# Optimization experiments

Measured on AMD Instinct MI355X. Metric: run time of the kernel, lower is better.

## Reference

```python
"""Hybrid decoder layer with Hymba-style parallel head groups.

Each layer computes
  h  = x + W_out [ SWA-GQA-sink(ALiBi) | MLA(decoupled rope) | memory cross-attn ](RMSNorm(x))
  out = h + SwiGLU(RMSNorm(h))
All three head groups read one combined input projection of the same normalised input.
Inputs : x (BATCH, SEQ, D_MODEL) f32, mem (BATCH, 256, D_MODEL) f32, positions (BATCH, SEQ) int32,
         plus per-layer parameters stacked on a leading DEPTH axis.
Output : (BATCH, SEQ, D_MODEL).
"""
import jax
import jax.numpy as jnp
from jax import lax
import numpy as np


D_MODEL = 2048
BATCH = 4
SEQ = 4096
DEPTH = 1

MEM_LEN = 256
BLOCK = 128
EPS = 1e-6
NEG_INF = -1e30

SWA_Q_HEADS = 16
SWA_KV_HEADS = 2
SWA_HEAD_DIM = 64
WINDOW = 128

MLA_HEADS = 4
MLA_Q_RANK = 512
MLA_KV_RANK = 512
MLA_NOPE_DIM = 128
MLA_ROPE_DIM = 64
MLA_V_DIM = 128
ROPE_THETA = 10000.0

MEM_HEADS = 4
MEM_HEAD_DIM = 128

MIX_WIDTH = SWA_Q_HEADS * SWA_HEAD_DIM + MLA_HEADS * MLA_V_DIM + MEM_HEADS * MEM_HEAD_DIM
IN_SIZES = (SWA_Q_HEADS * SWA_HEAD_DIM, SWA_KV_HEADS * SWA_HEAD_DIM, SWA_KV_HEADS * SWA_HEAD_DIM,
            MLA_Q_RANK, MLA_KV_RANK, MLA_ROPE_DIM, MEM_HEADS * MEM_HEAD_DIM)
IN_WIDTH = sum(IN_SIZES)
IN_SPLITS = tuple(int(v) for v in np.cumsum(IN_SIZES)[:-1])

D_FF = ((8 * D_MODEL + 3 * 256 - 1) // (3 * 256)) * 256


def rms_norm(x, g):
    xf = x.astype(jnp.float32)
    y = xf * lax.rsqrt(jnp.mean(xf * xf, axis=-1, keepdims=True) + EPS)
    return (y * g.astype(jnp.float32)).astype(x.dtype)


def alibi_slopes(n):
    return 2.0 ** (-8.0 * jnp.arange(1, n + 1, dtype=jnp.float32) / n)


def apply_rope(x, cos, sin):
    x1, x2 = jnp.split(x.astype(jnp.float32), 2, axis=-1)
    return jnp.concatenate([x1 * cos - x2 * sin, x1 * sin + x2 * cos], axis=-1).astype(x.dtype)


def swa_sink_attention(q, k, v, pos, sinks):
    b, s, _, d = q.shape
    nb = s // BLOCK
    g = SWA_Q_HEADS // SWA_KV_HEADS
    qb = q.reshape(b, nb, BLOCK, SWA_KV_HEADS, g, d)

    def with_prev(t):
        tb = t.reshape((b, nb, BLOCK) + t.shape[2:])
        prev = jnp.concatenate([jnp.zeros_like(tb[:, :1]), tb[:, :-1]], axis=1)
        return jnp.concatenate([prev, tb], axis=2)

    kb, vb, pk = with_prev(k), with_prev(v), with_prev(pos)
    pq = pos.reshape(b, nb, BLOCK)
    scores = jnp.einsum('bnqhgd,bnkhd->bnhgqk', qb, kb,
                        preferred_element_type=jnp.float32) * (d ** -0.5)
    dist = jnp.abs(pq[:, :, :, None] - pk[:, :, None, :]).astype(jnp.float32)
    slopes = alibi_slopes(SWA_Q_HEADS).reshape(SWA_KV_HEADS, g)
    scores = scores - slopes[None, None, :, :, None, None] * dist[:, :, None, None]
    qi = jnp.arange(BLOCK)[:, None] + BLOCK
    ki = jnp.arange(2 * BLOCK)[None, :]
    band = (ki <= qi) & (qi - ki < WINDOW)
    not_first = jnp.arange(nb)[:, None, None] > 0
    valid = band[None] & (not_first | (ki >= BLOCK)[None])
    scores = jnp.where(valid[None, :, None, None], scores, NEG_INF)
    sink = sinks.astype(jnp.float32).reshape(SWA_KV_HEADS, g)[None, None, :, :, None, None]
    m = jnp.maximum(jnp.max(scores, axis=-1, keepdims=True), sink)
    p = jnp.exp(scores - m)
    p = p / (jnp.sum(p, axis=-1, keepdims=True) + jnp.exp(sink - m))
    out = jnp.einsum('bnhgqk,bnkhd->bnqhgd', p.astype(v.dtype), vb)
    return out.reshape(b, s, SWA_Q_HEADS * d)


def mla_causal_attention(q_nope, q_rope, k_nope, k_rope, v):
    b, s, h, _ = q_nope.shape
    nb = s // BLOCK
    scale = (MLA_NOPE_DIM + MLA_ROPE_DIM) ** -0.5
    k_idx = jnp.arange(s)

    def to_blocks(t):
        return jnp.moveaxis(t.reshape((b, nb, BLOCK) + t.shape[2:]), 1, 0)

    def one_block(args):
        qn, qr, i = args
        sc = (jnp.einsum('bqhd,bkhd->bhqk', qn, k_nope, preferred_element_type=jnp.float32)
              + jnp.einsum('bqhd,bkd->bhqk', qr, k_rope, preferred_element_type=jnp.float32)) * scale
        q_idx = i * BLOCK + jnp.arange(BLOCK)
        sc = jnp.where(k_idx[None, :] <= q_idx[:, None], sc, NEG_INF)
        p = jax.nn.softmax(sc, axis=-1).astype(v.dtype)
        return jnp.einsum('bhqk,bkhd->bqhd', p, v)

    out = lax.map(one_block, (to_blocks(q_nope), to_blocks(q_rope), jnp.arange(nb)))
    return jnp.moveaxis(out, 0, 1).reshape(b, s, h * MLA_V_DIM)


def memory_cross_attention(q, k, v):
    b, s, h, d = q.shape
    sc = jnp.einsum('bshd,bmhd->bhsm', q, k, preferred_element_type=jnp.float32) * (d ** -0.5)
    p = jax.nn.softmax(sc, axis=-1).astype(v.dtype)
    return jnp.einsum('bhsm,bmhd->bshd', p, v).reshape(b, s, h * d)


def setup_inputs(seed: int = 0) -> dict:
    key = jax.random.key(seed)
    ks = iter(jax.random.split(key, 32))

    def nrm(shape, fan_in):
        return jax.random.normal(next(ks), shape, jnp.float32) * (fan_in ** -0.5)

    def gain(n):
        return 1.0 + 0.02 * jax.random.normal(next(ks), (DEPTH, n), jnp.float32)

    x = jax.random.normal(next(ks), (BATCH, SEQ, D_MODEL), jnp.float32)
    mem = jax.random.normal(next(ks), (BATCH, MEM_LEN, D_MODEL), jnp.float32)
    offsets = jax.random.randint(next(ks), (BATCH, 1), 0, 1024, dtype=jnp.int32)
    positions = offsets + jnp.arange(SEQ, dtype=jnp.int32)[None, :]
    return {
        "x": x,
        "mem": mem,
        "positions": positions,
        "attn_norm_g": gain(D_MODEL),
        "w_in": nrm((DEPTH, D_MODEL, IN_WIDTH), D_MODEL),
        "swa_q_norm_g": gain(SWA_HEAD_DIM),
        "swa_k_norm_g": gain(SWA_HEAD_DIM),
        "swa_sinks": 0.5 * jax.random.normal(next(ks), (DEPTH, SWA_Q_HEADS), jnp.float32),
        "mla_cq_norm_g": gain(MLA_Q_RANK),
        "mla_ckv_norm_g": gain(MLA_KV_RANK),
        "w_uq": nrm((DEPTH, MLA_Q_RANK, MLA_HEADS * (MLA_NOPE_DIM + MLA_ROPE_DIM)), MLA_Q_RANK),
        "w_ukv": nrm((DEPTH, MLA_KV_RANK, MLA_HEADS * (MLA_NOPE_DIM + MLA_V_DIM)), MLA_KV_RANK),
        "mla_qn_norm_g": gain(MLA_NOPE_DIM),
        "mla_qr_norm_g": gain(MLA_ROPE_DIM),
        "mla_kn_norm_g": gain(MLA_NOPE_DIM),
        "mla_kr_norm_g": gain(MLA_ROPE_DIM),
        "mem_norm_g": gain(D_MODEL),
        "w_mem_kv": nrm((DEPTH, D_MODEL, 2 * MEM_HEADS * MEM_HEAD_DIM), D_MODEL),
        "mem_q_norm_g": gain(MEM_HEAD_DIM),
        "mem_k_norm_g": gain(MEM_HEAD_DIM),
        "w_out": nrm((DEPTH, MIX_WIDTH, D_MODEL), MIX_WIDTH),
        "ffn_norm_g": gain(D_MODEL),
        "w_gate": nrm((DEPTH, D_MODEL, D_FF), D_MODEL),
        "w_up": nrm((DEPTH, D_MODEL, D_FF), D_MODEL),
        "w_down": nrm((DEPTH, D_FF, D_MODEL), D_FF),
    }


def reference(x, mem, positions, attn_norm_g, w_in, swa_q_norm_g, swa_k_norm_g, swa_sinks,
              mla_cq_norm_g, mla_ckv_norm_g, w_uq, w_ukv, mla_qn_norm_g, mla_qr_norm_g,
              mla_kn_norm_g, mla_kr_norm_g, mem_norm_g, w_mem_kv, mem_q_norm_g, mem_k_norm_g,
              w_out, ffn_norm_g, w_gate, w_up, w_down):
    b, s, _ = x.shape
    m_len = mem.shape[1]
    inv_freq = ROPE_THETA ** (-jnp.arange(0, MLA_ROPE_DIM, 2, dtype=jnp.float32) / MLA_ROPE_DIM)
    ang = positions.astype(jnp.float32)[..., None] * inv_freq
    cos, sin = jnp.cos(ang), jnp.sin(ang)
    h = x
    for l in range(DEPTH):
        hn = rms_norm(h, attn_norm_g[l])
        proj = hn @ w_in[l]
        q_a, k_a, v_a, c_q, c_kv, k_r, q_m = jnp.split(proj, IN_SPLITS, axis=-1)

        q_a = rms_norm(q_a.reshape(b, s, SWA_Q_HEADS, SWA_HEAD_DIM), swa_q_norm_g[l])
        k_a = rms_norm(k_a.reshape(b, s, SWA_KV_HEADS, SWA_HEAD_DIM), swa_k_norm_g[l])
        v_a = v_a.reshape(b, s, SWA_KV_HEADS, SWA_HEAD_DIM)
        y_a = swa_sink_attention(q_a, k_a, v_a, positions, swa_sinks[l])

        q_b = (rms_norm(c_q, mla_cq_norm_g[l]) @ w_uq[l]).reshape(
            b, s, MLA_HEADS, MLA_NOPE_DIM + MLA_ROPE_DIM)
        kv_b = (rms_norm(c_kv, mla_ckv_norm_g[l]) @ w_ukv[l]).reshape(
            b, s, MLA_HEADS, MLA_NOPE_DIM + MLA_V_DIM)
        q_nope = rms_norm(q_b[..., :MLA_NOPE_DIM], mla_qn_norm_g[l])
        q_rope = apply_rope(rms_norm(q_b[..., MLA_NOPE_DIM:], mla_qr_norm_g[l]),
                            cos[:, :, None], sin[:, :, None])
        k_nope = rms_norm(kv_b[..., :MLA_NOPE_DIM], mla_kn_norm_g[l])
        v_b = kv_b[..., MLA_NOPE_DIM:]
        k_rope = apply_rope(rms_norm(k_r, mla_kr_norm_g[l]), cos, sin)
        y_b = mla_causal_attention(q_nope, q_rope, k_nope, k_rope, v_b)

        q_m = rms_norm(q_m.reshape(b, s, MEM_HEADS, MEM_HEAD_DIM), mem_q_norm_g[l])
        kv_m = (rms_norm(mem, mem_norm_g[l]) @ w_mem_kv[l]).reshape(
            b, m_len, 2, MEM_HEADS, MEM_HEAD_DIM)
        k_m = rms_norm(kv_m[:, :, 0], mem_k_norm_g[l])
        v_m = kv_m[:, :, 1]
        y_m = memory_cross_attention(q_m, k_m, v_m)

        h = h + jnp.concatenate([y_a, y_b, y_m], axis=-1) @ w_out[l]

        fn = rms_norm(h, ffn_norm_g[l])
        h = h + (jax.nn.silu(fn @ w_gate[l]) * (fn @ w_up[l])) @ w_down[l]
    return h
```

## Files before the change

kernel.hip:

```cpp
#include <hip/hip_runtime.h>
#include <hip/hip_cooperative_groups.h>
#include <cstdio>
#include <cstdint>
namespace cg = cooperative_groups;

#ifndef N_LAUNCHES
#define N_LAUNCHES 1
#endif

#define LAS __attribute__((address_space(3)))
typedef unsigned short bf16_t;
typedef short bf16x8 __attribute__((ext_vector_type(8)));
typedef short s16x4 __attribute__((ext_vector_type(4)));
typedef float f32x4 __attribute__((ext_vector_type(4)));
typedef float f32x16 __attribute__((ext_vector_type(16)));
typedef unsigned u32x4 __attribute__((ext_vector_type(4)));
typedef unsigned u32x2 __attribute__((ext_vector_type(2)));
typedef float f32x2_t __attribute__((ext_vector_type(2)));
typedef __bf16 bf16x2_t __attribute__((ext_vector_type(2)));

constexpr int BATCH = 4, SEQ = 4096, MTOK = BATCH * SEQ, DM = 2048, MEML = 256, MMEM = BATCH * MEML;
constexpr int INW = 2880, INP = 3072, DFF = 5632;
constexpr int C_QA = 0, C_KA = 1024, C_VA = 1152, C_CQ = 1280, C_CKV = 1792, C_KR = 2304, C_QM = 2368;
constexpr int NQKV = 1792;
constexpr float EPS = 1e-6f;
constexpr float LOG2E = 1.4426950408889634f;
constexpr float QS_SWA = 0.125f * LOG2E;
constexpr float QS_MLA = 0.07216878364870322f * LOG2E;
constexpr float QS_MEM = 0.08838834764831845f * LOG2E;

constexpr size_t al256(size_t x) { return (x + 255) & ~(size_t)255; }
constexpr size_t WS_CTL = 0;
constexpr size_t WS_SSQ = 32768;
constexpr size_t CTL_ZERO_BYTES = WS_SSQ + (size_t)3 * MTOK * 4;
constexpr int CW_BAR = 4096;
constexpr size_t WS_XRMS = al256(WS_SSQ + (size_t)3 * MTOK * 4);
constexpr size_t WS_GINV = WS_XRMS + (size_t)MTOK * 4;
constexpr size_t WS_WIN = al256(WS_GINV + (size_t)DM * 4);
constexpr size_t WS_WUQKV = WS_WIN + (size_t)INP * DM * 2;
constexpr size_t WS_WMEM = WS_WUQKV + (size_t)NQKV * 512 * 2;
constexpr size_t WS_WOUT = WS_WMEM + (size_t)1024 * DM * 2;
constexpr size_t WS_WGU = WS_WOUT + (size_t)DM * DM * 2;
constexpr size_t WS_WDN = WS_WGU + (size_t)2 * DFF * DM * 2;
constexpr size_t WS_XN = WS_WDN + (size_t)DM * DFF * 2;
constexpr size_t WS_Y = WS_XN + (size_t)MTOK * DM * 2;
constexpr size_t WS_MEMN = WS_Y + (size_t)MTOK * DM * 2;
constexpr size_t WS_KVM = WS_MEMN + (size_t)MMEM * INP * 2;
constexpr size_t WS_KVMP = WS_KVM + (size_t)MMEM * 1024 * 2;
constexpr size_t WS_BIG = WS_KVMP + (size_t)4 * MMEM * 1024 * 4;
constexpr size_t WS_PROJ = WS_BIG;
constexpr size_t WS_QKVB = WS_PROJ + (size_t)MTOK * INP * 2;
constexpr size_t WS_ACT = WS_BIG;
constexpr size_t WS_END1 = WS_QKVB + (size_t)MTOK * NQKV * 2, WS_END2 = WS_ACT + (size_t)MTOK * DFF * 2;
constexpr size_t WS_END = WS_END1 > WS_END2 ? WS_END1 : WS_END2;
static_assert(WS_END <= (size_t)512 * 1024 * 1024, "workspace map exceeds 512 MiB");

constexpr int RING_BYTES = 131072;
constexpr int MISC_OFF = RING_BYTES;
constexpr int LDS_BYTES = 147456;

__device__ __forceinline__ unsigned cvtpk(float lo, float hi) { f32x2_t v = {lo, hi}; bf16x2_t b = __builtin_convertvector(v, bf16x2_t); return __builtin_bit_cast(unsigned, b); }
__device__ __forceinline__ float bflo(unsigned w) { return __uint_as_float(w << 16); }
__device__ __forceinline__ float bfhi(unsigned w) { return __uint_as_float(w & 0xffff0000u); }
__device__ __forceinline__ float bf1(bf16_t v) { return __uint_as_float(((unsigned)v) << 16); }
__device__ __forceinline__ void unpack8(const u32x4 w, float (&f)[8]) {
    f[0] = bflo(w.x); f[1] = bfhi(w.x); f[2] = bflo(w.y); f[3] = bfhi(w.y); f[4] = bflo(w.z); f[5] = bfhi(w.z); f[6] = bflo(w.w); f[7] = bfhi(w.w); }
__device__ __forceinline__ u32x4 pack8(const float (&f)[8]) { u32x4 w; w.x = cvtpk(f[0], f[1]); w.y = cvtpk(f[2], f[3]); w.z = cvtpk(f[4], f[5]); w.w = cvtpk(f[6], f[7]); return w; }
template <int W> __device__ __forceinline__ float group_sum(float v) {
#pragma unroll
    for (int o = 1; o < W; o <<= 1) v += __shfl_xor(v, o);
    return v; }

__device__ __forceinline__ void rope_cs(int pos, int i, float& c, float& s) {
    const float inv = __builtin_amdgcn_exp2f(-(float)i * (13.287712379549449f / 32.0f));
    const float ang = (float)pos * inv;
    const float n = rintf(ang * 0.15915494309189535f);
    float r = fmaf(-n, 6.28125f, ang); r = fmaf(-n, 1.9353071795864769e-3f, r);
    const float rev = r * 0.15915494309189535f;
    s = __builtin_amdgcn_sinf(rev); c = __builtin_amdgcn_cosf(rev);
}


namespace pg8 {
constexpr int BM = 256, BK = 64, HALF = 128, HTB = HALF * BK * 2, STAGE_BYTES = 8 * HTB, NXCD = 8, WGM = 8;
__host__ __device__ __forceinline__ int lds_byte(int r, int c) { const int st = (r >> 4) * 2 + (c >> 5), rr = r & 15, cc = c & 31, ob = rr * 64 + cc * 2; return st * 1024 + (ob ^ (((ob >> 9) & 1) << 5)); }
__host__ __device__ __forceinline__ void stage_rc(int b, int& R, int& C) { const int st = b / 1024, sb = b % 1024, swz = sb ^ (((sb >> 9) & 1) << 5); R = (st >> 1) * 16 + swz / 64; C = (st & 1) * 32 + (swz % 64) / 2; }
__host__ __device__ __forceinline__ int perm32(int rho) { const int n = rho >> 4, i = rho & 15; return 8 * (i >> 2) + 4 * n + (i & 3); }

struct Unit { int pm, pn, kind, ks; };
struct Gemm { const bf16_t* A; const bf16_t* Bt; int lda, ldb, K, a_split_pn, a_split_off; };

struct StaticOrder {
    int nM, nN, nwg, G, c;
    __device__ void init(int M, int N, int G_, int c_) { nM = M / BM; nN = N / BM; nwg = nM * nN; G = G_; c = c_; }
    __device__ bool next(int i, Unit& u) const {
        const long L = (long)i * G + c; if (L >= nwg) return false;
        int wgid = (int)L; { const int q = nwg / NXCD, r = nwg % NXCD, xcd = wgid % NXCD, off = wgid / NXCD; wgid = (xcd < r ? xcd * (q + 1) : r * (q + 1) + (xcd - r) * q) + off; }
        const int nig = WGM * nN, gid = wgid / nig, fm = gid * WGM, gsz = (nM - fm) < WGM ? (nM - fm) : WGM;
        u.pm = fm + ((wgid % nig) % gsz); u.pn = (wgid % nig) / gsz; u.kind = 0; u.ks = 0; return true;
    }
    __device__ __forceinline__ void ptrs(const Gemm& g, const Unit& u, const char*& a, const char*& b) const {
        a = (const char*)g.A + (size_t)u.pm * (BM * 2) * g.lda + (u.pn >= g.a_split_pn ? (size_t)g.a_split_off * 2 : (size_t)0);
        b = (const char*)g.Bt + (size_t)u.pn * (BM * 2) * g.ldb;
    }
};
struct UpMemOrder {
    StaticOrder base; const bf16_t* memn; const bf16_t* wmems;
    __device__ void init(int M, int N, int G_, int c_, const bf16_t* memn_, const bf16_t* wmems_) { base.init(M, N, G_, c_); memn = memn_; wmems = wmems_; }
    __device__ bool next(int i, Unit& u) const {
        if (base.next(i, u)) return true;
        const long L = (long)i * base.G + base.c - base.nwg; if (L >= 64) return false;
        const int q = (int)L, tile = q >> 2; u.kind = 1; u.ks = q & 3; u.pm = tile >> 2; u.pn = tile & 3; return true;
    }
    __device__ __forceinline__ void ptrs(const Gemm& g, const Unit& u, const char*& a, const char*& b) const {
        if (u.kind == 0) { base.ptrs(g, u, a, b); return; }
        a = (const char*)memn + ((size_t)u.pm * BM * g.lda + (size_t)u.ks * 512) * 2;
        b = (const char*)wmems + ((size_t)u.ks * 1024 * 512 + (size_t)u.pn * BM * 512) * 2;
    }
};

struct EpiBf16 {
    static constexpr bool PERM = true; static constexpr int NPRE = 0;
    bf16_t* O; int ldc;
    __device__ __forceinline__ void operator()(const f32x4 (&acc)[2][2][4][2], const Unit& u, int wr, int wc, int fr, int fq) const {
        const int row0 = u.pm * BM + wr * 64 + fr, col0 = u.pn * BM + wc * 32 + 8 * fq;
#pragma unroll
        for (int ai = 0; ai < 2; ++ai)
#pragma unroll
            for (int m = 0; m < 4; ++m) { bf16_t* rowp = O + (size_t)(row0 + ai * HALF + m * 16) * ldc + col0;
#pragma unroll
                for (int bj = 0; bj < 2; ++bj) { const f32x4 v0 = acc[ai][bj][m][0], v1 = acc[ai][bj][m][1];
                    u32x4 w; w.x = cvtpk(v0[0], v0[1]); w.y = cvtpk(v0[2], v0[3]); w.z = cvtpk(v1[0], v1[1]); w.w = cvtpk(v1[2], v1[3]);
                    *(u32x4*)(rowp + bj * HALF) = w; } }
    }
};
struct EpiInProj {
    static constexpr bool PERM = true; static constexpr int NPRE = 0;
    bf16_t* O; float* ssq_cq; float* ssq_ckv; const float* g_ka; const float* g_kr; const int* positions;
    __device__ __forceinline__ void operator()(const f32x4 (&acc)[2][2][4][2], const Unit& u, int wr, int wc, int fr, int fq) const {
        const int row0 = u.pm * BM + wr * 64 + fr;
        const int pn = u.pn;
        if (pn == 4 || pn == 9) {
            const int cbase = pn * BM + 64 * wc + 8 * fq;
            const bool norm = (pn == 4) ? (wc < 2) : (wc == 0);
            const float* gg = (pn == 4) ? g_ka : g_kr;
            float gv[2][8];
#pragma unroll
            for (int bj = 0; bj < 2; ++bj)
#pragma unroll
                for (int i = 0; i < 8; ++i) gv[bj][i] = norm ? gg[32 * bj + 8 * fq + i] : 1.0f;
#pragma unroll
            for (int ai = 0; ai < 2; ++ai)
#pragma unroll
                for (int m = 0; m < 4; ++m) { const int row = row0 + ai * HALF + m * 16;
                    float v[2][8];
#pragma unroll
                    for (int bj = 0; bj < 2; ++bj)
#pragma unroll
                        for (int n = 0; n < 2; ++n)
#pragma unroll
                            for (int e = 0; e < 4; ++e) v[bj][4 * n + e] = acc[ai][bj][m][n][e];
                    {
                        float ss = 0.f;
#pragma unroll
                        for (int bj = 0; bj < 2; ++bj)
#pragma unroll
                            for (int i = 0; i < 8; ++i) ss += v[bj][i] * v[bj][i];
                        ss += __shfl_xor(ss, 16); ss += __shfl_xor(ss, 32);
                        const float rstd = norm ? __builtin_amdgcn_rsqf(ss * (1.0f / 64) + EPS) : 1.0f;
#pragma unroll
                        for (int bj = 0; bj < 2; ++bj)
#pragma unroll
                            for (int i = 0; i < 8; ++i) v[bj][i] *= rstd * gv[bj][i];
                        const bool rope = norm && (pn == 9);
                        const int pos = positions[row];
#pragma unroll
                        for (int i = 0; i < 8; ++i) { float c_, s_; rope_cs(pos, 8 * fq + i, c_, s_); if (!rope) { c_ = 1.0f; s_ = 0.0f; } const float x1 = v[0][i], x2 = v[1][i]; v[0][i] = x1 * c_ - x2 * s_; v[1][i] = x1 * s_ + x2 * c_; }
                    }
#pragma unroll
                    for (int bj = 0; bj < 2; ++bj) *(u32x4*)(O + (size_t)row * INP + cbase + 32 * bj) = pack8(v[bj]);
                }
            return;
        }
        const int col0 = pn * BM + wc * 32 + 8 * fq;
        float* ssq = (pn == 5 || pn == 6) ? ssq_cq : ((pn == 7 || pn == 8) ? ssq_ckv : nullptr);
#pragma unroll
        for (int ai = 0; ai < 2; ++ai)
#pragma unroll
            for (int m = 0; m < 4; ++m) { const int row = row0 + ai * HALF + m * 16; bf16_t* rowp = O + (size_t)row * INP + col0; float s = 0.f;
#pragma unroll
                for (int bj = 0; bj < 2; ++bj) { const f32x4 v0 = acc[ai][bj][m][0], v1 = acc[ai][bj][m][1];
                    u32x4 w; w.x = cvtpk(v0[0], v0[1]); w.y = cvtpk(v0[2], v0[3]); w.z = cvtpk(v1[0], v1[1]); w.w = cvtpk(v1[2], v1[3]);
                    *(u32x4*)(rowp + bj * HALF) = w;
                    s += (v0[0] * v0[0] + v0[1] * v0[1]) + (v0[2] * v0[2] + v0[3] * v0[3]) + (v1[0] * v1[0] + v1[1] * v1[1]) + (v1[2] * v1[2] + v1[3] * v1[3]); }
                if (ssq) { s += __shfl_xor(s, 16); s += __shfl_xor(s, 32); if (fq == 0) atomicAdd(ssq + row, s); } }
    }
};
struct EpiUpProj {
    static constexpr bool PERM = true; static constexpr int NPRE = 0;
    bf16_t* O; const float* ssq_cq; const float* ssq_ckv; float* kvmp; LAS float* xch; const float* g_kn;
    __device__ __forceinline__ void operator()(const f32x4 (&acc)[2][2][4][2], const Unit& u, int wr, int wc, int fr, int fq) const {
        const int row0 = u.pm * BM + wr * 64 + fr, col0 = u.pn * BM + wc * 32 + 8 * fq;
        if (u.kind == 1) {
#pragma unroll
            for (int ai = 0; ai < 2; ++ai)
#pragma unroll
                for (int m = 0; m < 4; ++m) { float* rowp = kvmp + ((size_t)u.ks * MMEM + row0 + ai * HALF + m * 16) * 1024 + col0;
#pragma unroll
                    for (int bj = 0; bj < 2; ++bj) { *(f32x4*)(rowp + bj * HALF) = acc[ai][bj][m][0]; *(f32x4*)(rowp + bj * HALF + 4) = acc[ai][bj][m][1]; } }
            return;
        }
        const float* ssq = (u.pn < 3) ? ssq_cq : ssq_ckv;
        float rstd[2][4];
#pragma unroll
        for (int ai = 0; ai < 2; ++ai)
#pragma unroll
            for (int m = 0; m < 4; ++m) rstd[ai][m] = __builtin_amdgcn_rsqf(ssq[row0 + ai * HALF + m * 16] * (1.0f / 512) + EPS);
        if (u.pn >= 3) {
#pragma unroll
            for (int ai = 0; ai < 2; ++ai)
#pragma unroll
                for (int m = 0; m < 4; ++m) { const f32x4 a0 = acc[ai][0][m][0] * rstd[ai][m], a1 = acc[ai][0][m][1] * rstd[ai][m];
                    float s = (a0[0] * a0[0] + a0[1] * a0[1]) + (a0[2] * a0[2] + a0[3] * a0[3]) + (a1[0] * a1[0] + a1[1] * a1[1]) + (a1[2] * a1[2] + a1[3] * a1[3]);
                    s += __shfl_xor(s, 16); s += __shfl_xor(s, 32);
                    if (fq == 0) xch[(ai * HALF + wr * 64 + m * 16 + fr) * 4 + wc] = s; }
            asm volatile("s_waitcnt lgkmcnt(0)" ::: "memory"); __builtin_amdgcn_s_barrier(); asm volatile("" ::: "memory");
            float gk[8];
#pragma unroll
            for (int i = 0; i < 8; ++i) gk[i] = g_kn[32 * wc + 8 * fq + i];
#pragma unroll
            for (int ai = 0; ai < 2; ++ai)
#pragma unroll
                for (int m = 0; m < 4; ++m) { const int row = row0 + ai * HALF + m * 16; bf16_t* rowp = O + (size_t)row * NQKV + col0;
                    const f32x4 ps = *(const LAS f32x4*)(xch + (ai * HALF + wr * 64 + m * 16 + fr) * 4);
                    const float r2 = __builtin_amdgcn_rsqf(((ps[0] + ps[1]) + (ps[2] + ps[3])) * (1.0f / 128) + EPS) * rstd[ai][m];
                    { const f32x4 v0 = acc[ai][0][m][0] * r2, v1 = acc[ai][0][m][1] * r2;
                      u32x4 w; w.x = cvtpk(v0[0] * gk[0], v0[1] * gk[1]); w.y = cvtpk(v0[2] * gk[2], v0[3] * gk[3]); w.z = cvtpk(v1[0] * gk[4], v1[1] * gk[5]); w.w = cvtpk(v1[2] * gk[6], v1[3] * gk[7]);
                      *(u32x4*)(rowp) = w; }
                    { const f32x4 v0 = acc[ai][1][m][0] * rstd[ai][m], v1 = acc[ai][1][m][1] * rstd[ai][m];
                      u32x4 w; w.x = cvtpk(v0[0], v0[1]); w.y = cvtpk(v0[2], v0[3]); w.z = cvtpk(v1[0], v1[1]); w.w = cvtpk(v1[2], v1[3]);
                      *(u32x4*)(rowp + HALF) = w; } }
            return;
        }
#pragma unroll
        for (int ai = 0; ai < 2; ++ai)
#pragma unroll
            for (int m = 0; m < 4; ++m) { const int row = row0 + ai * HALF + m * 16; bf16_t* rowp = O + (size_t)row * NQKV + col0;
#pragma unroll
                for (int bj = 0; bj < 2; ++bj) { const f32x4 v0 = acc[ai][bj][m][0] * rstd[ai][m], v1 = acc[ai][bj][m][1] * rstd[ai][m];
                    u32x4 w; w.x = cvtpk(v0[0], v0[1]); w.y = cvtpk(v0[2], v0[3]); w.z = cvtpk(v1[0], v1[1]); w.w = cvtpk(v1[2], v1[3]);
                    *(u32x4*)(rowp + bj * HALF) = w; } }
    }
};
struct EpiOutProj {
    static constexpr bool PERM = true; static constexpr int NPRE = 0;
    const bf16_t* xn; const float* xrms; const float* ginv; bf16_t* hb; float* ssq;
    __device__ __forceinline__ void operator()(const f32x4 (&acc)[2][2][4][2], const Unit& u, int wr, int wc, int fr, int fq) const {
        const int row0 = u.pm * BM + wr * 64 + fr, col0 = u.pn * BM + wc * 32 + 8 * fq;
        f32x4 gi[2][2];
#pragma unroll
        for (int bj = 0; bj < 2; ++bj) { gi[bj][0] = *(const f32x4*)(ginv + col0 + bj * HALF); gi[bj][1] = *(const f32x4*)(ginv + col0 + bj * HALF + 4); }
#pragma unroll
        for (int ai = 0; ai < 2; ++ai) {
            u32x4 xv[4][2]; float rm[4];
#pragma unroll
            for (int m = 0; m < 4; ++m) { const int row = row0 + ai * HALF + m * 16; const size_t off = (size_t)row * DM + col0; rm[m] = xrms[row];
#pragma unroll
                for (int bj = 0; bj < 2; ++bj) xv[m][bj] = *(const u32x4*)(xn + off + bj * HALF); }
            asm volatile("" ::: "memory");
#pragma unroll
            for (int m = 0; m < 4; ++m) { const int row = row0 + ai * HALF + m * 16; const size_t off = (size_t)row * DM + col0; float s = 0.f;
#pragma unroll
                for (int bj = 0; bj < 2; ++bj) { const u32x4 xw = xv[m][bj]; const float r = rm[m];
                    f32x4 x0, x1; x0[0] = bflo(xw.x); x0[1] = bfhi(xw.x); x0[2] = bflo(xw.y); x0[3] = bfhi(xw.y); x1[0] = bflo(xw.z); x1[1] = bfhi(xw.z); x1[2] = bflo(xw.w); x1[3] = bfhi(xw.w);
                    const f32x4 h0 = x0 * (gi[bj][0] * r) + acc[ai][bj][m][0], h1 = x1 * (gi[bj][1] * r) + acc[ai][bj][m][1];
                    u32x4 w; w.x = cvtpk(h0[0], h0[1]); w.y = cvtpk(h0[2], h0[3]); w.z = cvtpk(h1[0], h1[1]); w.w = cvtpk(h1[2], h1[3]);
                    *(u32x4*)(hb + off + bj * HALF) = w;
                    s += (h0[0] * h0[0] + h0[1] * h0[1]) + (h0[2] * h0[2] + h0[3] * h0[3]) + (h1[0] * h1[0] + h1[1] * h1[1]) + (h1[2] * h1[2] + h1[3] * h1[3]); }
                s += __shfl_xor(s, 16); s += __shfl_xor(s, 32);
                if (fq == 0) atomicAdd(ssq + row, s); }
            asm volatile("" ::: "memory");
        }
    }
};
struct EpiSwiGLU {
    static constexpr bool PERM = true; static constexpr int NPRE = 8;
    bf16_t* act; const float* ssq;
    __device__ __forceinline__ void pre(float (&p)[8], const Unit& u, int wr, int wc, int fr, int fq) const {
        const int row0 = u.pm * BM + wr * 64 + fr;
#pragma unroll
        for (int ai = 0; ai < 2; ++ai)
#pragma unroll
            for (int m = 0; m < 4; ++m) p[ai * 4 + m] = ssq[row0 + ai * HALF + m * 16];
    }
    __device__ __forceinline__ void operator()(const f32x4 (&acc)[2][2][4][2], const Unit& u, int wr, int wc, int fr, int fq, const float (&p)[8]) const {
        const int row0 = u.pm * BM + wr * 64 + fr, col0 = u.pn * HALF + wc * 32 + 8 * fq;
        float sq[2][4];
#pragma unroll
        for (int ai = 0; ai < 2; ++ai)
#pragma unroll
            for (int m = 0; m < 4; ++m) sq[ai][m] = p[ai * 4 + m];
#pragma unroll
        for (int ai = 0; ai < 2; ++ai)
#pragma unroll
            for (int m = 0; m < 4; ++m) { const int row = row0 + ai * HALF + m * 16;
                const float rstd = __builtin_amdgcn_rsqf(sq[ai][m] * (1.0f / DM) + EPS);
                float a[8];
#pragma unroll
                for (int n = 0; n < 2; ++n)
#pragma unroll
                    for (int e = 0; e < 4; ++e) { const float g = acc[ai][0][m][n][e] * rstd, up = acc[ai][1][m][n][e] * rstd;
                        const float sg = g * __builtin_amdgcn_rcpf(1.0f + __builtin_amdgcn_exp2f(-g * LOG2E));
                        a[n * 4 + e] = sg * up; }
                *(u32x4*)(act + (size_t)row * DFF + col0) = pack8(a); }
    }
};
struct EpiDown {
    static constexpr bool PERM = true; static constexpr int NPRE = 0;
    float* out; const bf16_t* hb;
    __device__ __forceinline__ void operator()(const f32x4 (&acc)[2][2][4][2], const Unit& u, int wr, int wc, int fr, int fq) const {
        const int row0 = u.pm * BM + wr * 64 + fr, col0 = u.pn * BM + wc * 32 + 8 * fq;
        u32x4 hw[2][4][2];
#pragma unroll
        for (int ai = 0; ai < 2; ++ai)
#pragma unroll
            for (int m = 0; m < 4; ++m) { const size_t off = (size_t)(row0 + ai * HALF + m * 16) * DM + col0;
#pragma unroll
                for (int bj = 0; bj < 2; ++bj) hw[ai][m][bj] = *(const u32x4*)(hb + off + bj * HALF); }
        asm volatile("" ::: "memory");
#pragma unroll
        for (int ai = 0; ai < 2; ++ai)
#pragma unroll
            for (int m = 0; m < 4; ++m) { const size_t off = (size_t)(row0 + ai * HALF + m * 16) * DM + col0;
#pragma unroll
                for (int bj = 0; bj < 2; ++bj) { const u32x4 w = hw[ai][m][bj];
                    f32x4 h0, h1; h0[0] = bflo(w.x); h0[1] = bfhi(w.x); h0[2] = bflo(w.y); h0[3] = bfhi(w.y); h1[0] = bflo(w.z); h1[1] = bfhi(w.z); h1[2] = bflo(w.w); h1[3] = bfhi(w.w);
                    *(f32x4*)(out + off + bj * HALF) = h0 + acc[ai][bj][m][0]; *(f32x4*)(out + off + bj * HALF + 4) = h1 + acc[ai][bj][m][1]; } }
    }
};

template <class Epi, class Sched, bool ALIGN_EPI = true>
__device__ __forceinline__ void gemm_phase(LAS unsigned char* lds, const Gemm g, const Sched& S, const Epi& E) {
    const int tid = threadIdx.x, wid = __builtin_amdgcn_readfirstlane(tid >> 6), lane = tid & 63, wr = wid >> 2, wc = wid & 3, fr = lane & 15, fq = lane >> 4;
    const int K = g.K, nt = K / BK;
    unsigned voffA[2], voffB[2];
#pragma unroll
    for (int i = 0; i < 2; ++i) { int R, C; stage_rc(tid * 16 + i * 8192, R, C); const int Rb = Epi::PERM ? ((R & ~31) + perm32(R & 31)) : R;
        voffA[i] = (unsigned)(R * g.lda + C) * 2u; voffB[i] = (unsigned)(Rb * g.ldb + C) * 2u; }
    const size_t kstep = (size_t)(BK * 2);
    const size_t hstepA = (size_t)HALF * g.lda * 2, hstepB = (size_t)HALF * g.ldb * 2;
    const unsigned ldsw = (unsigned)wid * 1024u;
    const int aoff = lds_byte(wr * 64 + fr, fq * 8), boff = lds_byte(wc * 32 + fr, fq * 8);
#define PG8_SA(b, h) (((b) * 2 + (h)) * HTB)
#define PG8_SB(b, h) ((4 + (b) * 2 + (h)) * HTB)
#define PG8_STAGE(bufoff, gbase, voff) do { _Pragma("unroll") for (int _i = 0; _i < 2; ++_i) \
        __builtin_amdgcn_global_load_lds((const unsigned*)((const char*)(gbase) + (voff)[_i]), (LAS unsigned*)(lds + (bufoff) + ldsw + _i * 8192), 16, 0, 0); } while (0)
#define PG8_LDA(dst, b, h) do { _Pragma("unroll") for (int m = 0; m < 4; ++m) _Pragma("unroll") for (int k = 0; k < 2; ++k) dst[m][k] = *(const LAS bf16x8*)(lds + PG8_SA(b, h) + aoff + m * 2048 + k * 1024); } while (0)
#define PG8_LDB(dst, b, h) do { _Pragma("unroll") for (int n = 0; n < 2; ++n) _Pragma("unroll") for (int k = 0; k < 2; ++k) dst[n][k] = *(const LAS bf16x8*)(lds + PG8_SB(b, h) + boff + n * 2048 + k * 1024); } while (0)
#define PG8_MMA(ai, bj, At, Bt) do { __builtin_amdgcn_s_setprio(1); _Pragma("unroll") for (int m = 0; m < 4; ++m) _Pragma("unroll") for (int n = 0; n < 2; ++n) _Pragma("unroll") for (int k = 0; k < 2; ++k) \
        acc[ai][bj][m][n] = __builtin_amdgcn_mfma_f32_16x16x32_bf16(Bt[n][k], At[m][k], acc[ai][bj][m][n], 0, 0, 0); __builtin_amdgcn_s_setprio(0); } while (0)
#define PG8_WAIT_V(n) asm volatile("s_waitcnt vmcnt(" #n ")" ::: "memory")
#define PG8_WAIT_L(n) asm volatile("s_waitcnt lgkmcnt(" #n ")" ::: "memory")
#define PG8_BAR __builtin_amdgcn_s_barrier()
#define PG8_SCHED __builtin_amdgcn_sched_barrier(0)
    Unit cur, nxt; int ui = 0;
    if (!S.next(0, cur)) return;
    f32x4 acc[2][2][4][2];
#pragma unroll
    for (int a = 0; a < 2; ++a)
#pragma unroll
        for (int b = 0; b < 2; ++b)
#pragma unroll
            for (int m = 0; m < 4; ++m)
#pragma unroll
                for (int n = 0; n < 2; ++n) acc[a][b][m][n] = (f32x4){0.f, 0.f, 0.f, 0.f};
    bf16x8 At[4][2], B0[2][2], B1[2][2];
    float epf[Epi::NPRE > 0 ? Epi::NPRE : 1];
    const char* cA; const char* cB; S.ptrs(g, cur, cA, cB);
    PG8_STAGE(PG8_SB(0, 0), cB, voffB); PG8_STAGE(PG8_SB(0, 1), cB + hstepB, voffB); PG8_STAGE(PG8_SA(0, 0), cA, voffA); PG8_STAGE(PG8_SA(0, 1), cA + hstepA, voffA);
    if (wr == 1) PG8_BAR;
    PG8_WAIT_V(2); PG8_BAR;
    PG8_STAGE(PG8_SB(1, 0), cB + kstep, voffB); PG8_STAGE(PG8_SA(1, 0), cA + kstep, voffA); PG8_STAGE(PG8_SB(1, 1), cB + hstepB + kstep, voffB);
    PG8_WAIT_V(6); PG8_BAR;
    for (;;) {
        const bool has_next = S.next(ui + 1, nxt);
        const char* nA = cA; const char* nB = cB; if (has_next) S.ptrs(g, nxt, nA, nB);
        for (int t = 0; t < nt; t += 2) {
            const bool last = (t == nt - 2);
            if constexpr (Epi::NPRE > 0) { if (last) E.pre(epf, cur, wr, wc, fr, fq); }
            const char* a1 = cA + (size_t)(t + 1) * kstep;
            const char* a2 = last ? nA : cA + (size_t)(t + 2) * kstep; const char* b2 = last ? nB : cB + (size_t)(t + 2) * kstep;
            const char* a3 = a2 + kstep; const char* b3 = b2 + kstep;
            PG8_LDB(B0, 0, 0); PG8_LDB(B1, 0, 1); PG8_SCHED; PG8_LDA(At, 0, 0); PG8_STAGE(PG8_SA(1, 1), a1 + hstepA, voffA);
            PG8_WAIT_V(8); PG8_WAIT_L(0); PG8_BAR; PG8_MMA(0, 0, At, B0); PG8_MMA(0, 1, At, B1); PG8_BAR; PG8_SCHED;
            PG8_LDA(At, 0, 1); PG8_STAGE(PG8_SB(0, 0), b2, voffB); PG8_STAGE(PG8_SB(0, 1), b2 + hstepB, voffB); PG8_STAGE(PG8_SA(0, 0), a2, voffA);
            PG8_WAIT_V(8); PG8_WAIT_L(0); PG8_BAR; PG8_MMA(1, 0, At, B0); PG8_MMA(1, 1, At, B1); PG8_BAR; PG8_SCHED;
            PG8_LDB(B0, 1, 0); PG8_LDB(B1, 1, 1); PG8_SCHED; PG8_LDA(At, 1, 0); PG8_STAGE(PG8_SA(0, 1), a2 + hstepA, voffA);
            PG8_WAIT_V(8); PG8_WAIT_L(0); PG8_BAR; PG8_MMA(0, 0, At, B0); PG8_MMA(0, 1, At, B1); PG8_BAR; PG8_SCHED;
            PG8_LDA(At, 1, 1); PG8_STAGE(PG8_SB(1, 0), b3, voffB); PG8_STAGE(PG8_SB(1, 1), b3 + hstepB, voffB); PG8_STAGE(PG8_SA(1, 0), a3, voffA);
            PG8_WAIT_V(8); PG8_WAIT_L(0); PG8_BAR; PG8_MMA(1, 0, At, B0); PG8_MMA(1, 1, At, B1); PG8_BAR; PG8_SCHED;
        }
        if constexpr (ALIGN_EPI) { if (wr == 0) PG8_BAR; }
        if constexpr (Epi::NPRE > 0) E(acc, cur, wr, wc, fr, fq, epf); else E(acc, cur, wr, wc, fr, fq);
        if (!has_next) break;
#pragma unroll
        for (int a = 0; a < 2; ++a)
#pragma unroll
            for (int b = 0; b < 2; ++b)
#pragma unroll
                for (int m = 0; m < 4; ++m)
#pragma unroll
                    for (int n = 0; n < 2; ++n) acc[a][b][m][n] = (f32x4){0.f, 0.f, 0.f, 0.f};
        cur = nxt; cA = nA; cB = nB; ++ui;
        if constexpr (ALIGN_EPI) { if (wr == 1) PG8_BAR; }
    }
    PG8_WAIT_V(0);
    if constexpr (!ALIGN_EPI) { if (wr == 0) PG8_BAR; }
    PG8_BAR;
#undef PG8_SA
#undef PG8_SB
#undef PG8_STAGE
#undef PG8_LDA
#undef PG8_LDB
#undef PG8_MMA
#undef PG8_WAIT_V
#undef PG8_WAIT_L
#undef PG8_BAR
#undef PG8_SCHED
}
}


#define XB_TMO      128
#define XB_XCNT(j)  (256  + 64 * (j))
#define XB_XSUB(j)  (1280 + 64 * (j))
#define XB_XGEN(j)  (2304 + 64 * (j))
#define XB_TOP      3328
#define XB_TOPGEN   3392
#define XCD_BAR_WORDS 3456
#define XB_SPIN_CAP (1u << 18)
__device__ __forceinline__ unsigned xb_ld(unsigned* p)              { return __hip_atomic_load(p, __ATOMIC_RELAXED, __HIP_MEMORY_SCOPE_AGENT); }
__device__ __forceinline__ unsigned xb_add(unsigned* p, unsigned v) { return __hip_atomic_fetch_add(p, v, __ATOMIC_RELAXED, __HIP_MEMORY_SCOPE_AGENT); }
__device__ __forceinline__ unsigned xb_xcc_id() { return (unsigned)__builtin_amdgcn_s_getreg((3 << 11) | 20) & 0xFu; }
#define XB_SPIN(cond, bar) do { unsigned _sp = 0; while (cond) { __builtin_amdgcn_s_sleep(1); \
    if ((++_sp & 255u) == 0u) { if (xb_ld(&(bar)[XB_TMO])) break; if (_sp > XB_SPIN_CAP) { atomicAdd(&(bar)[XB_TMO], 1u); break; } } } } while (0)
struct XcdBarrier { unsigned* bar; unsigned x; volatile LAS unsigned* st; };
__device__ __forceinline__ XcdBarrier xcd_barrier_post(unsigned* bar, volatile LAS unsigned* st) {
    XcdBarrier b; b.bar = bar; b.x = xb_xcc_id(); b.st = st;
    if (threadIdx.x == 0) (void)xb_add(&bar[XB_XCNT(b.x)], 1u);
    return b;
}
__device__ __forceinline__ void xcd_barrier_complete(unsigned* bar, unsigned x, unsigned& nloc, unsigned& nx) {
    const unsigned G = gridDim.x * gridDim.y * gridDim.z;
    unsigned sum, cnt, mine, sp = 0u;
    for (;;) {
        sum = 0u; cnt = 0u; mine = 0u;
#pragma unroll
        for (unsigned j = 0; j < 16; ++j) { const unsigned c = xb_ld(&bar[XB_XCNT(j)]); sum += c; cnt += (c > 0u) ? 1u : 0u; mine = (j == x) ? c : mine; }
        if (sum == G) break;
        __builtin_amdgcn_s_sleep(1);
        if ((++sp & 255u) == 0u) { if (xb_ld(&bar[XB_TMO])) break; if (sp > XB_SPIN_CAP) { atomicAdd(&bar[XB_TMO], 1u); break; } }
    }
    nloc = mine > 0u ? mine : 1u; nx = cnt > 0u ? cnt : 1u;
}
__device__ __forceinline__ void xcd_barrier(const XcdBarrier& b) {
    asm volatile("s_waitcnt vmcnt(0)" ::: "memory");
    __syncthreads();
    if (threadIdx.x == 0) {
        unsigned* bar = b.bar;
        __builtin_amdgcn_s_waitcnt(0);
        unsigned nloc = b.st[0], nx = b.st[1];
        if (nloc == 0u) { xcd_barrier_complete(bar, b.x, nloc, nx); b.st[0] = nloc; b.st[1] = nx; }
        const unsigned old = xb_add(&bar[XB_XSUB(b.x)], 1u);
        const unsigned gen = old / nloc;
        if (old + 1u == (gen + 1u) * nloc) {
            __builtin_amdgcn_fence(__ATOMIC_RELEASE, "agent");
            asm volatile("s_waitcnt vmcnt(0)" ::: "memory");
            const unsigned og = xb_add(&bar[XB_TOP], 1u);
            const unsigned tg = og / nx;
            if (og + 1u == (tg + 1u) * nx) xb_add(&bar[XB_TOPGEN], 1u);
            else XB_SPIN(xb_ld(&bar[XB_TOPGEN]) == tg, bar);
            __builtin_amdgcn_fence(__ATOMIC_ACQUIRE, "agent");
            xb_add(&bar[XB_XGEN(b.x)], 1u);
            asm volatile("s_waitcnt vmcnt(0)" ::: "memory");
        } else {
            XB_SPIN(xb_ld(&bar[XB_XGEN(b.x)]) == gen, bar);
            __builtin_amdgcn_fence(__ATOMIC_ACQUIRE, "agent");
            asm volatile("s_waitcnt vmcnt(0)" ::: "memory");
        }
    }
    __syncthreads();
}

struct Args { const void* in[25]; float* out; unsigned char* ws; int lo, hi, att_lo, att_hi; };

__device__ __forceinline__ void p0_transpose_item(const float* W, int K, int N, bf16_t* WT, int mode, const float* kscale, LAS unsigned* scr, int item, int lane, int kslice = 0) {
    const int nblk = N / 64, kb = item / nblk, nb = item % nblk, k0 = 64 * kb, n0 = 64 * nb;
    const int lr = lane >> 4, lc = (lane & 15) * 4;
    f32x4 va[8], vb[8];
#pragma unroll
    for (int i = 0; i < 8; ++i) { const int kp = lr + 4 * i; const float* p = W + (size_t)(k0 + 2 * kp) * N + n0 + lc; va[i] = *(const f32x4*)p; vb[i] = *(const f32x4*)(p + N); }
#pragma unroll
    for (int i = 0; i < 8; ++i) { const int kp = lr + 4 * i;
        if (kscale) { const float s0 = kscale[k0 + 2 * kp], s1 = kscale[k0 + 2 * kp + 1]; va[i] = va[i] * s0; vb[i] = vb[i] * s1; }
        LAS unsigned* d = scr + kp * 65 + lc;
        d[0] = cvtpk(va[i].x, vb[i].x); d[1] = cvtpk(va[i].y, vb[i].y); d[2] = cvtpk(va[i].z, vb[i].z); d[3] = cvtpk(va[i].w, vb[i].w); }
    asm volatile("s_waitcnt lgkmcnt(0)" ::: "memory");
    const int c = lane & 7;
    const bool special = (mode == 3) && ((n0 >> 8) == 4 || (n0 >> 8) == 9);
    const int r0 = (mode == 0 || mode == 3) ? n0 : ((n0 >> 7) * 256 + (n0 & 127) + (mode == 2 ? 128 : 0));
#pragma unroll
    for (int j = 0; j < 8; ++j) { const int n = (lane >> 3) + 8 * j; const LAS unsigned* sp = scr + (4 * c) * 65 + n;
        u32x4 o; o.x = sp[0]; o.y = sp[65]; o.z = sp[130]; o.w = sp[195];
        const int row = special ? ((n0 & ~255) + 128 * (n >> 5) + 32 * ((n0 >> 6) & 3) + (n & 31)) : (r0 + n);
        if (kslice) *(u32x4*)(WT + (size_t)(k0 / kslice) * N * kslice + (size_t)row * kslice + (k0 % kslice) + 8 * c) = o;
        else *(u32x4*)(WT + (size_t)row * K + k0 + 8 * c) = o; }
    asm volatile("s_waitcnt lgkmcnt(0)" ::: "memory");
}
__device__ __forceinline__ void rms_row2_to_bf16(const float* xrow0, const float* xrow1, const float* g, bf16_t* orow0, bf16_t* orow1, int lane, float* rms0 = nullptr) {
    const f32x4* xa = (const f32x4*)xrow0 + lane; const f32x4* xb = (const f32x4*)xrow1 + lane; const f32x4* gr = (const f32x4*)g + lane;
    f32x4 va[8], vb[8]; float sa = 0.f, sb = 0.f;
#pragma unroll
    for (int j = 0; j < 8; ++j) { va[j] = xa[64 * j]; vb[j] = xb[64 * j]; }
#pragma unroll
    for (int j = 0; j < 8; ++j) { sa += (va[j].x * va[j].x + va[j].y * va[j].y) + (va[j].z * va[j].z + va[j].w * va[j].w); sb += (vb[j].x * vb[j].x + vb[j].y * vb[j].y) + (vb[j].z * vb[j].z + vb[j].w * vb[j].w); }
    const float qa = sqrtf(group_sum<64>(sa) * (1.0f / DM) + EPS), qb = sqrtf(group_sum<64>(sb) * (1.0f / DM) + EPS);
    const float ra = 1.0f / qa, rb = 1.0f / qb;
    if (rms0 && lane == 0) { rms0[0] = qa; rms0[1] = qb; }
    u32x2* oa = (u32x2*)orow0 + lane; u32x2* ob = (u32x2*)orow1 + lane;
#pragma unroll
    for (int j = 0; j < 8; ++j) { const f32x4 gg = gr[64 * j];
        u32x2 w; w.x = cvtpk(va[j].x * ra * gg.x, va[j].y * ra * gg.y); w.y = cvtpk(va[j].z * ra * gg.z, va[j].w * ra * gg.w); oa[64 * j] = w;
        u32x2 w2; w2.x = cvtpk(vb[j].x * rb * gg.x, vb[j].y * rb * gg.y); w2.y = cvtpk(vb[j].z * rb * gg.z, vb[j].w * rb * gg.w); ob[64 * j] = w2; }
}

constexpr int N_MLA_UNITS = 256, N_MEM_UNITS = 64, N_SWA_UNITS = 256, N_ATT_UNITS = N_MLA_UNITS + N_MEM_UNITS + N_SWA_UNITS;
constexpr int CV_OUT = (DM / 64) * (DM / 64), CV_G = (DM / 64) * (DFF / 64), CV_DN = (DFF / 64) * (DM / 64), CV_ITEMS = CV_OUT + 2 * CV_G + CV_DN, N_CONV_UNITS = CV_ITEMS / 8;
static_assert(CV_ITEMS % 8 == 0, "conversion items per unit");
constexpr int N_QUEUE_UNITS = N_ATT_UNITS + N_CONV_UNITS;
__device__ __forceinline__ int crow(int r, int hi) { return (r & 3) + 8 * (r >> 2) + 4 * hi; }


template <int S0, int NSEG> __device__ __forceinline__ float qseg_rstd(const bf16x8* qf, float qscale) {
    float ss = 0.f;
#pragma unroll
    for (int s = 0; s < NSEG; ++s) { float f[8]; unpack8(__builtin_bit_cast(u32x4, qf[S0 + s]), f);
#pragma unroll
        for (int j = 0; j < 8; ++j) ss += f[j] * f[j]; }
    ss += __shfl_xor(ss, 32);
    return 1.0f / sqrtf(ss * (1.0f / (16 * NSEG)) + EPS) * qscale;
}
__device__ __forceinline__ void qfrag_scale(const bf16x8 q, const float* g, float rstd, float (&f)[8]) {
    unpack8(__builtin_bit_cast(u32x4, q), f);
    const f32x4 g0 = *(const f32x4*)g, g1 = *(const f32x4*)(g + 4);
    f[0] *= rstd * g0[0]; f[1] *= rstd * g0[1]; f[2] *= rstd * g0[2]; f[3] *= rstd * g0[3];
    f[4] *= rstd * g1[0]; f[5] *= rstd * g1[1]; f[6] *= rstd * g1[2]; f[7] *= rstd * g1[3];
}
template <int S0, int NSEG> __device__ __forceinline__ void qseg_norm(bf16x8* qf, const float* g, float qscale, int hi) {
    const float rstd = qseg_rstd<S0, NSEG>(qf, qscale);
#pragma unroll
    for (int s = 0; s < NSEG; ++s) { float f[8]; qfrag_scale(qf[S0 + s], g + 16 * s + 8 * hi, rstd, f); qf[S0 + s] = __builtin_bit_cast(bf16x8, pack8(f)); }
}
__device__ __forceinline__ void at_glds16(const void* gsrc, unsigned lds_dst) { unsigned keep;
    asm volatile("s_mov_b32 %0, m0\n\ts_mov_b32 m0, %2\n\ts_nop 0\n\tglobal_load_lds_dwordx4 %1, off\n\ts_mov_b32 m0, %0" : "=&s"(keep) : "v"(gsrc), "s"(lds_dst) : "memory"); }
template <int N> __device__ __forceinline__ void at_wait_vm() { asm volatile("s_waitcnt vmcnt(%0)" :: "n"(N) : "memory"); }
template <int D0, int D1> __device__ __forceinline__ const char* at_ksrc3(const bf16_t* k0, int ld0, const bf16_t* k1, int ld1, int key0, int col0, unsigned ko0, unsigned ko1) {
    if constexpr (D1 == 0) { return (const char*)k0 + ((size_t)key0 * ld0 + col0) * 2 + ko0; }
    else { return (col0 < D0) ? ((const char*)k0 + ((size_t)key0 * ld0 + col0) * 2 + ko0) : ((const char*)k1 + ((size_t)key0 * ld1 + (col0 - D0)) * 2 + ko1); }
}
template <int D0, int D1> __device__ __forceinline__ const char* at_ksrc2(const bf16_t* k0, int ld0, const bf16_t* k1, int ld1, int t, int c, unsigned ko0, unsigned ko1) {
    if constexpr (D1 == 0) { return (const char*)k0 + ((size_t)t * 64 * ld0 + c * 8) * 2 + ko0; }
    else { return (c * 8 < D0) ? ((const char*)k0 + ((size_t)t * 64 * ld0 + c * 8) * 2 + ko0) : ((const char*)k1 + ((size_t)t * 64 * ld1 + (c * 8 - D0)) * 2 + ko1); }
}
template <int D0, int D1> __device__ __forceinline__ const bf16_t* at_ksrc(const bf16_t* k0, int ld0, const bf16_t* k1, int ld1, size_t key, int c) {
    if constexpr (D1 == 0) { return k0 + key * ld0 + c * 8; }
    else { return (c * 8 < D0) ? (k0 + key * ld0 + c * 8) : (k1 + key * ld1 + (c * 8 - D0)); }
}
template <int D0, int D1, int DV, int MODE>
__device__ __forceinline__ void attn_unit(LAS unsigned char* lds, const bf16_t* qw, int q_ld, const bf16_t* k0, int ld0, const bf16_t* k1, int ld1, const bf16_t* vp, int ldv,
                                          bf16_t* ow, int o_ld, int t_begin, int t_end,
                                          int qabs  , int wave_tmax  , int wave_tmin,
                                          float slope2, float sink2, int pos_q, const int* posk_g  , bool first_block, const float* qg0, const float* qg1) {
    constexpr int DQK = D0 + D1, NKC = DQK / 8, KBYTES = DQK * 128, VBYTES = DV * 128, TBYTES = KBYTES + VBYTES, KI = NKC / 8, VI = DV / 64  , NS = DQK / 16, NDB = DV / 32;
    constexpr int NDMA = KI + VI;
    static_assert(3 * TBYTES + 1024 <= RING_BYTES, "attention LDS");
    int tid_ = threadIdx.x; asm volatile("" : "+v"(tid_));
    asm volatile("" : "+s"(qg0), "+s"(qg1));
    asm volatile("" : "+s"(t_begin), "+s"(t_end));
    const int tid = tid_, lane = tid & 63, wid = __builtin_amdgcn_readfirstlane(tid >> 6), r32 = lane & 31, hi = lane >> 5;
    LAS float* poskf = (LAS float*)(lds + 3 * TBYTES); const float pos_qf = (float)pos_q;
    const int voff = ((4 * hi + ((lane & 15) >> 2)) * 64) + (((lane >> 4) & 1) * 32) + ((lane & 3) * 8);
    const unsigned lds0 = (unsigned)(size_t)lds;
    const unsigned kr_ = (unsigned)(lane >> 3), kc_ = ((unsigned)(lane & 7) ^ kr_ ^ (unsigned)((wid >> 1) & 1));
    const unsigned ko0 = kr_ * (unsigned)ld0 * 2u + kc_ * 16u, ko1 = kr_ * (unsigned)ld1 * 2u + kc_ * 16u, vo = ((unsigned)(lane >> 2) * (unsigned)ldv + (unsigned)(lane & 3) * 8u) * 2u;
    unsigned kro[4];
#pragma unroll
    for (int j = 0; j < 4; ++j) kro[j] = (unsigned)((r32 >> 3) * 1024 + (r32 & 7) * 128) + (((unsigned)(2 * j + hi) ^ (unsigned)(r32 & 7) ^ (unsigned)((r32 >> 4) & 1)) * 16u);
#define AT_DMA(t, b) do { \
        _Pragma("unroll") for (int i = 0; i < KI; ++i) {   \
            const char* src = at_ksrc3<D0, D1>(k0, ld0, k1, ld1, (t) * 64 + 8 * wid, i * 64, ko0, ko1); \
            at_glds16(src, (unsigned)__builtin_amdgcn_readfirstlane((int)(lds0 + (unsigned)((b) * TBYTES + (i * 8 + wid) * 1024)))); } \
        _Pragma("unroll") for (int i = 0; i < VI; ++i) { const int p = wid + 8 * i, dblk = p >> 2, ks = p & 3; \
            const char* src = (const char*)vp + (((size_t)(t) * 64 + ks * 16) * ldv + dblk * 32) * 2 + vo; \
            at_glds16(src, (unsigned)__builtin_amdgcn_readfirstlane((int)(lds0 + (unsigned)((b) * TBYTES + KBYTES + p * 1024)))); } } while (0)
#define AT_BAR() do { asm volatile("" ::: "memory"); __builtin_amdgcn_s_barrier(); asm volatile("" ::: "memory"); } while (0)
    const int nt = t_end - t_begin;
    AT_DMA(t_begin, 0);
    if (nt > 1) AT_DMA(t_begin + 1, 1);
    if constexpr (MODE == 2) { if (tid < 256) poskf[tid] = (first_block && tid < 128) ? 0.f : (float)posk_g[tid]; }
    bf16x8 qf[NS];
#pragma unroll
    for (int s = 0; s < NS; ++s) qf[s] = *(const bf16x8*)(qw + (size_t)r32 * q_ld + 16 * s + 8 * hi);
    if constexpr (MODE == 0) qseg_norm<0, 8>(qf, qg0, QS_MEM, hi);
    if constexpr (MODE == 2) qseg_norm<0, 4>(qf, qg0, QS_SWA, hi);
    if constexpr (MODE == 1) {
        qseg_norm<0, 8>(qf, qg0, QS_MLA, hi);
        const float rstd = qseg_rstd<8, 4>(qf, QS_MLA);
#pragma unroll
        for (int sp = 0; sp < 2; ++sp) { float fa[8], fb[8]; qfrag_scale(qf[8 + sp], qg1 + 16 * sp + 8 * hi, rstd, fa); qfrag_scale(qf[10 + sp], qg1 + 16 * (sp + 2) + 8 * hi, rstd, fb);
#pragma unroll
            for (int j = 0; j < 8; ++j) { float c_, s_; rope_cs(pos_q, 16 * sp + 8 * hi + j, c_, s_); const float x1 = fa[j], x2 = fb[j]; fa[j] = x1 * c_ - x2 * s_; fb[j] = x1 * s_ + x2 * c_; }
            qf[8 + sp] = __builtin_bit_cast(bf16x8, pack8(fa)); qf[10 + sp] = __builtin_bit_cast(bf16x8, pack8(fb)); }
    }
    f32x16 o[NDB];
#pragma unroll
    for (int d = 0; d < NDB; ++d)
#pragma unroll
        for (int r = 0; r < 16; ++r) o[d][r] = 0.f;
    float m_run = (MODE == 2) ? sink2 : -1e30f, l_run = (MODE == 2 && hi == 0) ? 1.f : 0.f;
    if (nt > 1) at_wait_vm<NDMA>(); else at_wait_vm<0>();
    asm volatile("s_waitcnt lgkmcnt(0)" ::: "memory");
    AT_BAR();
    constexpr int NG = NS / 2;
#define AT_KRD(dst, g) do { _Pragma("unroll") for (int s4 = 0; s4 < 2; ++s4) { const int s_ = (g) * 2 + s4; dst[s4][0] = *(const LAS bf16x8*)(kb + kro[s_ & 3] + (s_ >> 2) * 8192); dst[s4][1] = *(const LAS bf16x8*)(kb + kro[s_ & 3] + (s_ >> 2) * 8192 + 4096); } } while (0)
#define AT_KMM(src, g) do { _Pragma("unroll") for (int s4 = 0; s4 < 2; ++s4) { p0 = __builtin_amdgcn_mfma_f32_32x32x16_bf16(src[s4][0], qf[(g) * 2 + s4], p0, 0, 0, 0); p1 = __builtin_amdgcn_mfma_f32_32x32x16_bf16(src[s4][1], qf[(g) * 2 + s4], p1, 0, 0, 0); } } while (0)
#define AT_VRD(dst, d) do { _Pragma("unroll") for (int ks = 0; ks < 4; ++ks) { \
        dst[ks][0] = __builtin_bit_cast(s16x4, __builtin_amdgcn_ds_read_tr16_b64_v4i16((LAS s16x4*)(vb + ((d) * 4 + ks) * 1024))); \
        dst[ks][1] = __builtin_bit_cast(s16x4, __builtin_amdgcn_ds_read_tr16_b64_v4i16((LAS s16x4*)(vb + ((d) * 4 + ks) * 1024 + 512))); } } while (0)
#define AT_VMM(src, d) do { } while (0)
#define AT_VMM2(src, d) do { _Pragma("unroll") for (int ks = 0; ks < 4; ++ks) { \
        const bf16x8 vf = (bf16x8){src[ks][0][0], src[ks][0][1], src[ks][0][2], src[ks][0][3], src[ks][1][0], src[ks][1][1], src[ks][1][2], src[ks][1][3]}; \
        o[d] = __builtin_amdgcn_mfma_f32_32x32x16_bf16(vf, __builtin_bit_cast(bf16x8, pw[ks]), o[d], 0, 0, 0); } } while (0)
#define AT_STEP(B, B2) do { \
        const int t = t_begin + jt; \
        const bool active = (t >= wave_tmin && t <= wave_tmax), more = (jt + 2 < nt); \
        if (more) AT_DMA(t + 2, (B2)); \
        if (active) { \
            const LAS unsigned char* kb = lds + (B) * TBYTES; \
            const LAS unsigned char* vb = lds + (B) * TBYTES + KBYTES + voff; \
            f32x16 p0, p1; \
        _Pragma("unroll") \
            for (int r = 0; r < 16; ++r) { p0[r] = 0.f; p1[r] = 0.f; } \
            { bf16x8 kf[2][2][2]; \
              AT_KRD(kf[0], 0); \
        _Pragma("unroll") \
              for (int g = 0; g < NG; ++g) { \
                  if (g + 1 < NG) AT_KRD(kf[(g + 1) & 1], g + 1); \
                  __builtin_amdgcn_sched_barrier(0); AT_KMM(kf[g & 1], g); __builtin_amdgcn_sched_barrier(0); } } \
            s16x4 va[4][2]; AT_VRD(va, 0); __builtin_amdgcn_sched_barrier(0); \
            if (MODE == 1) { \
                if (t * 64 + 63 > qabs - r32) { \
        _Pragma("unroll") \
                    for (int r = 0; r < 16; ++r) { const int key = t * 64 + crow(r, hi); if (key > qabs) p0[r] = -1e30f; if (key + 32 > qabs) p1[r] = -1e30f; } \
                } \
            } \
            float mx = p0[0]; \
        _Pragma("unroll") \
            for (int r = 1; r < 16; ++r) mx = fmaxf(mx, p0[r]); \
        _Pragma("unroll") \
            for (int r = 0; r < 16; ++r) mx = fmaxf(mx, p1[r]); \
            mx = fmaxf(mx, __shfl_xor(mx, 32)); \
              \
            const float mn = (mx > m_run + 8.0f) ? mx : m_run, alpha = __builtin_amdgcn_exp2f(m_run - mn); m_run = mn; \
            float rs = 0.f; \
        _Pragma("unroll") \
            for (int r = 0; r < 16; ++r) { p0[r] = __builtin_amdgcn_exp2f(p0[r] - mn); p1[r] = __builtin_amdgcn_exp2f(p1[r] - mn); rs += p0[r] + p1[r]; } \
            l_run = l_run * alpha + rs; \
            if (__builtin_amdgcn_ballot_w64(alpha != 1.0f) != 0ull) { \
        _Pragma("unroll") \
                for (int d = 0; d < NDB; ++d) \
        _Pragma("unroll") \
                    for (int r = 0; r < 16; ++r) o[d][r] *= alpha; \
            } \
            u32x4 pw[4]; \
        _Pragma("unroll") \
            for (int e = 0; e < 4; ++e) { pw[0][e] = cvtpk(p0[2 * e], p0[2 * e + 1]); pw[1][e] = cvtpk(p0[8 + 2 * e], p0[8 + 2 * e + 1]); pw[2][e] = cvtpk(p1[2 * e], p1[2 * e + 1]); pw[3][e] = cvtpk(p1[8 + 2 * e], p1[8 + 2 * e + 1]); } \
            { if constexpr (NDB > 1) { s16x4 vc[4][2]; AT_VRD(vc, 1); __builtin_amdgcn_sched_barrier(0); AT_VMM2(va, 0); __builtin_amdgcn_sched_barrier(0); \
                if constexpr (NDB > 2) { AT_VRD(va, 2); __builtin_amdgcn_sched_barrier(0); AT_VMM2(vc, 1); __builtin_amdgcn_sched_barrier(0); \
                  AT_VRD(vc, 3); __builtin_amdgcn_sched_barrier(0); AT_VMM2(va, 2); __builtin_amdgcn_sched_barrier(0); AT_VMM2(vc, 3); } \
                else { AT_VMM2(vc, 1); } } \
              else { AT_VMM2(va, 0); } } \
        } \
        if (more) at_wait_vm<NDMA>(); else at_wait_vm<0>(); \
        AT_BAR(); \
    } while (0)
    if (wid >= 4) __builtin_amdgcn_s_setprio(1);
    for (int jt = 0; jt < nt; ) {
        AT_STEP(0, 2); if (++jt >= nt) break;
        AT_STEP(1, 0); if (++jt >= nt) break;
        AT_STEP(2, 1); ++jt;
    }
#undef AT_STEP
    __builtin_amdgcn_s_setprio(0);
#undef AT_KRD
#undef AT_KMM
#undef AT_VRD
#undef AT_VMM
#undef AT_VMM2
#undef AT_DMA
#undef AT_BAR
    const float lt = l_run + __shfl_xor(l_run, 32);
    const float inv = __builtin_amdgcn_rcpf(lt);
    bf16_t* orow = ow + (size_t)r32 * o_ld;
#pragma unroll
    for (int d = 0; d < NDB; ++d)
#pragma unroll
        for (int j2 = 0; j2 < 2; ++j2) {
            u32x2 P0, P1;
            P0.x = cvtpk(o[d][8 * j2] * inv, o[d][8 * j2 + 1] * inv); P0.y = cvtpk(o[d][8 * j2 + 2] * inv, o[d][8 * j2 + 3] * inv);
            P1.x = cvtpk(o[d][8 * j2 + 4] * inv, o[d][8 * j2 + 5] * inv); P1.y = cvtpk(o[d][8 * j2 + 6] * inv, o[d][8 * j2 + 7] * inv);
            const unsigned sx = hi ? P0.x : P1.x, sy = hi ? P0.y : P1.y;
            const unsigned rx = (unsigned)__shfl_xor((int)sx, 32), ry = (unsigned)__shfl_xor((int)sy, 32);
            u32x4 w;
            if (hi == 0) { w.x = P0.x; w.y = P0.y; w.z = rx; w.w = ry; } else { w.x = rx; w.y = ry; w.z = P1.x; w.w = P1.y; }
            *(u32x4*)(orow + 32 * d + 16 * j2 + 8 * hi) = w;
        }
}


__device__ __forceinline__ void swa_unit(LAS unsigned char* lds, const bf16_t* PROJ, bf16_t* Y, const int* positions, const float* qg, const float* sinks, int b, int n, int kvh) {
    int tid_ = threadIdx.x; asm volatile("" : "+v"(tid_));
    asm volatile("" : "+s"(qg), "+s"(sinks));
    const int tid = tid_, lane = tid & 63, wid = __builtin_amdgcn_readfirstlane(tid >> 6), r32 = lane & 31, hi = lane >> 5, w4 = wid & 3;
    constexpr int SLOT = 16384, KB_ = 8192;
    LAS float* poskf = (LAS float*)(lds + 4 * SLOT);
    const int t_begin = (n == 0) ? 2 : 0;
    const long key0 = (long)b * SEQ + 128 * (n - 1);
    const bf16_t* Kg = PROJ + key0 * INP + C_KA + kvh * 64; const bf16_t* Vg = PROJ + key0 * INP + C_VA + kvh * 64;
    const unsigned lds0 = (unsigned)(size_t)lds;
    { const unsigned kr_ = (unsigned)(lane >> 3), kc_ = ((unsigned)(lane & 7) ^ kr_ ^ (unsigned)((wid >> 1) & 1));
      const unsigned ko = kr_ * (unsigned)INP * 2u + kc_ * 16u, vo = ((unsigned)(lane >> 2) * (unsigned)INP + (unsigned)(lane & 3) * 8u) * 2u;
      for (int t = t_begin; t < 4; ++t) {
          at_glds16((const char*)Kg + ((size_t)(t * 64 + 8 * wid) * INP) * 2 + ko, (unsigned)__builtin_amdgcn_readfirstlane((int)(lds0 + (unsigned)(t * SLOT + wid * 1024))));
          at_glds16((const char*)Vg + (((size_t)(t * 64 + (wid & 3) * 16)) * INP + (wid >> 2) * 32) * 2 + vo, (unsigned)__builtin_amdgcn_readfirstlane((int)(lds0 + (unsigned)(t * SLOT + KB_ + wid * 1024)))); }
      if (tid < 256) poskf[tid] = (n == 0 && tid < 128) ? 0.f : (float)positions[key0 + tid]; }
    unsigned kro[4];
#pragma unroll
    for (int j = 0; j < 4; ++j) kro[j] = (unsigned)((r32 >> 3) * 1024 + (r32 & 7) * 128) + (((unsigned)(2 * j + hi) ^ (unsigned)(r32 & 7) ^ (unsigned)((r32 >> 4) & 1)) * 16u);
    const int voff = ((4 * hi + ((lane & 15) >> 2)) * 64) + (((lane >> 4) & 1) * 32) + ((lane & 3) * 8);
    const size_t tok0 = (size_t)b * SEQ + 128 * n + 32 * w4;
    const float pos_qf = (float)positions[tok0 + r32];
    const int qloc = 32 * w4 + r32;
    const int tlo = (w4 < 2) ? t_begin : (t_begin > 1 ? t_begin : 1), thi = (w4 < 2) ? 2 : 3;
    float sk4[4];
#pragma unroll
    for (int i = 0; i < 4; ++i) sk4[i] = sinks[kvh * 8 + i * 2 + (wid >> 2)];
    bf16x8 qn[4];
    { const bf16_t* qw = PROJ + tok0 * INP + C_QA + (kvh * 8 + (wid >> 2)) * 64;
#pragma unroll
      for (int s = 0; s < 4; ++s) qn[s] = *(const bf16x8*)(qw + (size_t)r32 * INP + 16 * s + 8 * hi); }
#pragma unroll 1
    for (int hp = 0; hp < 4; ++hp) {
        const int head = kvh * 8 + hp * 2 + (wid >> 2);
        bf16x8 qf[4];
#pragma unroll
        for (int s = 0; s < 4; ++s) qf[s] = qn[s];
        if (hp < 3) { const bf16_t* qw = PROJ + tok0 * INP + C_QA + (head + 2) * 64;
#pragma unroll
            for (int s = 0; s < 4; ++s) qn[s] = *(const bf16x8*)(qw + (size_t)r32 * INP + 16 * s + 8 * hi); }
        { const float* qg2 = qg; asm volatile("" : "+s"(qg2)); qseg_norm<0, 4>(qf, qg2, QS_SWA, hi); }
        const float slope2 = __builtin_amdgcn_exp2f(-0.5f * (float)(head + 1)) * LOG2E, sink2 = ((hp == 0) ? sk4[0] : (hp == 1) ? sk4[1] : (hp == 2) ? sk4[2] : sk4[3]) * LOG2E;
        if (hp == 0) { asm volatile("s_waitcnt vmcnt(0) lgkmcnt(0)" ::: "memory"); __builtin_amdgcn_s_barrier(); asm volatile("" ::: "memory"); }
        f32x16 o[2];
#pragma unroll
        for (int d = 0; d < 2; ++d)
#pragma unroll
            for (int r = 0; r < 16; ++r) o[d][r] = 0.f;
        float m_run = sink2, l_run = (hi == 0) ? 1.f : 0.f;
#pragma unroll 1
        for (int t = tlo; t <= thi; ++t) {
            const LAS unsigned char* kb = lds + t * SLOT;
            const bool n0 = (2 * t >= w4) && (2 * t <= w4 + 4), n1 = (2 * t + 1 >= w4) && (2 * t + 1 <= w4 + 4);
            f32x16 p0, p1;
#pragma unroll
            for (int r = 0; r < 16; ++r) { p0[r] = 0.f; p1[r] = 0.f; }
            bf16x8 ka[4][2];
#pragma unroll
            for (int s4 = 0; s4 < 4; ++s4) { ka[s4][0] = *(const LAS bf16x8*)(kb + kro[s4]); ka[s4][1] = *(const LAS bf16x8*)(kb + kro[s4] + 4096); }
            if (n0) {
#pragma unroll
                for (int s4 = 0; s4 < 4; ++s4) p0 = __builtin_amdgcn_mfma_f32_32x32x16_bf16(ka[s4][0], qf[s4], p0, 0, 0, 0); }
            if (n1) {
#pragma unroll
                for (int s4 = 0; s4 < 4; ++s4) p1 = __builtin_amdgcn_mfma_f32_32x32x16_bf16(ka[s4][1], qf[s4], p1, 0, 0, 0); }
            const LAS unsigned char* vb = lds + t * SLOT + KB_ + voff;
            s16x4 va[2][4][2];
#pragma unroll
            for (int d = 0; d < 2; ++d)
#pragma unroll
                for (int ks = 0; ks < 4; ++ks) {
                    va[d][ks][0] = __builtin_bit_cast(s16x4, __builtin_amdgcn_ds_read_tr16_b64_v4i16((LAS s16x4*)(vb + (d * 4 + ks) * 1024)));
                    va[d][ks][1] = __builtin_bit_cast(s16x4, __builtin_amdgcn_ds_read_tr16_b64_v4i16((LAS s16x4*)(vb + (d * 4 + ks) * 1024 + 512))); }
            const int qk0 = 128 + qloc - t * 64 - 4 * hi;
            float mx = -1e30f;
            if (n0) {
#pragma unroll
                for (int r = 0; r < 16; ++r) {
                    const int kl = (r & 3) + 8 * (r >> 2), ki0 = t * 64 + 4 * hi + kl;
                    const float b0 = fmaf(-slope2, fabsf(pos_qf - poskf[ki0]), p0[r]);
                    p0[r] = ((unsigned)(qk0 - kl) < 128u) ? b0 : -1e30f;
                    mx = fmaxf(mx, p0[r]);
                } }
            if (n1) {
#pragma unroll
                for (int r = 0; r < 16; ++r) {
                    const int kl = (r & 3) + 8 * (r >> 2), ki0 = t * 64 + 4 * hi + kl;
                    const float b1 = fmaf(-slope2, fabsf(pos_qf - poskf[ki0 + 32]), p1[r]);
                    p1[r] = ((unsigned)(qk0 - kl - 32) < 128u) ? b1 : -1e30f;
                    mx = fmaxf(mx, p1[r]);
                } }
            mx = fmaxf(mx, __shfl_xor(mx, 32));
            const float mn = (mx > m_run + 8.0f) ? mx : m_run, alpha = __builtin_amdgcn_exp2f(m_run - mn); m_run = mn;
            float rs = 0.f;
            if (n0) {
#pragma unroll
                for (int r = 0; r < 16; ++r) { p0[r] = __builtin_amdgcn_exp2f(p0[r] - mn); rs += p0[r]; } }
            if (n1) {
#pragma unroll
                for (int r = 0; r < 16; ++r) { p1[r] = __builtin_amdgcn_exp2f(p1[r] - mn); rs += p1[r]; } }
            l_run = l_run * alpha + rs;
            if (__builtin_amdgcn_ballot_w64(alpha != 1.0f) != 0ull) {
#pragma unroll
                for (int d = 0; d < 2; ++d)
#pragma unroll
                    for (int r = 0; r < 16; ++r) o[d][r] *= alpha;
            }
            if (n0) {
                u32x4 pw[2];
#pragma unroll
                for (int e = 0; e < 4; ++e) { pw[0][e] = cvtpk(p0[2 * e], p0[2 * e + 1]); pw[1][e] = cvtpk(p0[8 + 2 * e], p0[8 + 2 * e + 1]); }
#pragma unroll
                for (int d = 0; d < 2; ++d)
#pragma unroll
                    for (int ks = 0; ks < 2; ++ks) {
                        const bf16x8 vf = (bf16x8){va[d][ks][0][0], va[d][ks][0][1], va[d][ks][0][2], va[d][ks][0][3], va[d][ks][1][0], va[d][ks][1][1], va[d][ks][1][2], va[d][ks][1][3]};
                        o[d] = __builtin_amdgcn_mfma_f32_32x32x16_bf16(vf, __builtin_bit_cast(bf16x8, pw[ks]), o[d], 0, 0, 0); } }
            if (n1) {
                u32x4 pw[2];
#pragma unroll
                for (int e = 0; e < 4; ++e) { pw[0][e] = cvtpk(p1[2 * e], p1[2 * e + 1]); pw[1][e] = cvtpk(p1[8 + 2 * e], p1[8 + 2 * e + 1]); }
#pragma unroll
                for (int d = 0; d < 2; ++d)
#pragma unroll
                    for (int ks = 2; ks < 4; ++ks) {
                        const bf16x8 vf = (bf16x8){va[d][ks][0][0], va[d][ks][0][1], va[d][ks][0][2], va[d][ks][0][3], va[d][ks][1][0], va[d][ks][1][1], va[d][ks][1][2], va[d][ks][1][3]};
                        o[d] = __builtin_amdgcn_mfma_f32_32x32x16_bf16(vf, __builtin_bit_cast(bf16x8, pw[ks - 2]), o[d], 0, 0, 0); } }
        }
        const float lt = l_run + __shfl_xor(l_run, 32);
        const float inv = __builtin_amdgcn_rcpf(lt);
        bf16_t* orow = Y + (tok0 + r32) * DM + head * 64;
#pragma unroll
        for (int d = 0; d < 2; ++d)
#pragma unroll
            for (int j2 = 0; j2 < 2; ++j2) {
                u32x2 P0, P1;
                P0.x = cvtpk(o[d][8 * j2] * inv, o[d][8 * j2 + 1] * inv); P0.y = cvtpk(o[d][8 * j2 + 2] * inv, o[d][8 * j2 + 3] * inv);
                P1.x = cvtpk(o[d][8 * j2 + 4] * inv, o[d][8 * j2 + 5] * inv); P1.y = cvtpk(o[d][8 * j2 + 6] * inv, o[d][8 * j2 + 7] * inv);
                const unsigned sx = hi ? P0.x : P1.x, sy = hi ? P0.y : P1.y;
                const unsigned rx = (unsigned)__shfl_xor((int)sx, 32), ry = (unsigned)__shfl_xor((int)sy, 32);
                u32x4 w;
                if (hi == 0) { w.x = P0.x; w.y = P0.y; w.z = rx; w.w = ry; } else { w.x = rx; w.y = ry; w.z = P1.x; w.w = P1.y; }
                *(u32x4*)(orow + 32 * d + 16 * j2 + 8 * hi) = w;
            }
    }
    asm volatile("s_waitcnt lgkmcnt(0)" ::: "memory"); __builtin_amdgcn_s_barrier(); asm volatile("" ::: "memory");
}


__device__ __forceinline__ void mem_unit(LAS unsigned char* lds, const bf16_t* PROJ, const bf16_t* KVM, bf16_t* Y, const float* qg, int b, int h, int qq) {
    int tid_ = threadIdx.x; asm volatile("" : "+v"(tid_));
    asm volatile("" : "+s"(qg));
    const int tid = tid_, lane = tid & 63, wid = __builtin_amdgcn_readfirstlane(tid >> 6), r32 = lane & 31, hi = lane >> 5;
    constexpr int SLOT = 32768, KB_ = 16384;
    const bf16_t* Kg = KVM + (size_t)b * MEML * 1024 + h * 128; const bf16_t* Vg = Kg + 512;
    const unsigned lds0 = (unsigned)(size_t)lds;
    { const unsigned kr_ = (unsigned)(lane >> 3), kc_ = ((unsigned)(lane & 7) ^ kr_ ^ (unsigned)((wid >> 1) & 1));
      const unsigned ko = kr_ * 1024u * 2u + kc_ * 16u, vo = ((unsigned)(lane >> 2) * 1024u + (unsigned)(lane & 3) * 8u) * 2u;
      for (int t = 0; t < 4; ++t) {
#pragma unroll
          for (int i = 0; i < 2; ++i) {
              at_glds16((const char*)Kg + ((size_t)(t * 64 + 8 * wid) * 1024 + i * 64) * 2 + ko, (unsigned)__builtin_amdgcn_readfirstlane((int)(lds0 + (unsigned)(t * SLOT + (i * 8 + wid) * 1024))));
              const int p = wid + 8 * i, dblk = p >> 2, ks = p & 3;
              at_glds16((const char*)Vg + (((size_t)(t * 64 + ks * 16)) * 1024 + dblk * 32) * 2 + vo, (unsigned)__builtin_amdgcn_readfirstlane((int)(lds0 + (unsigned)(t * SLOT + KB_ + p * 1024)))); } } }
    unsigned kro[4];
#pragma unroll
    for (int j = 0; j < 4; ++j) kro[j] = (unsigned)((r32 >> 3) * 1024 + (r32 & 7) * 128) + (((unsigned)(2 * j + hi) ^ (unsigned)(r32 & 7) ^ (unsigned)((r32 >> 4) & 1)) * 16u);
    const int voff = ((4 * hi + ((lane & 15) >> 2)) * 64) + (((lane >> 4) & 1) * 32) + ((lane & 3) * 8);
    bf16x8 qn[8];
    { const bf16_t* qw = PROJ + ((size_t)b * SEQ + 256 * (4 * qq) + 32 * wid) * INP + C_QM + h * 128;
#pragma unroll
      for (int s = 0; s < 8; ++s) qn[s] = *(const bf16x8*)(qw + (size_t)r32 * INP + 16 * s + 8 * hi); }
#pragma unroll 1
    for (int pass = 0; pass < 4; ++pass) {
        const size_t tok0 = (size_t)b * SEQ + 256 * (4 * qq + pass) + 32 * wid;
        bf16x8 qf[8];
#pragma unroll
        for (int s = 0; s < 8; ++s) qf[s] = qn[s];
        if (pass < 3) { const bf16_t* qw = PROJ + (tok0 + 256) * INP + C_QM + h * 128;
#pragma unroll
            for (int s = 0; s < 8; ++s) qn[s] = *(const bf16x8*)(qw + (size_t)r32 * INP + 16 * s + 8 * hi); }
        { const float* qg2 = qg; asm volatile("" : "+s"(qg2)); qseg_norm<0, 8>(qf, qg2, QS_MEM, hi); }
        if (pass == 0) { asm volatile("s_waitcnt vmcnt(0) lgkmcnt(0)" ::: "memory"); __builtin_amdgcn_s_barrier(); asm volatile("" ::: "memory"); }
        f32x16 o[4];
#pragma unroll
        for (int d = 0; d < 4; ++d)
#pragma unroll
            for (int r = 0; r < 16; ++r) o[d][r] = 0.f;
        float m_run = -1e30f, l_run = 0.f;
#pragma unroll 1
        for (int t = 0; t < 4; ++t) {
            const LAS unsigned char* kb = lds + t * SLOT;
            const LAS unsigned char* vb = lds + t * SLOT + KB_ + voff;
            f32x16 p0, p1;
#pragma unroll
            for (int r = 0; r < 16; ++r) { p0[r] = 0.f; p1[r] = 0.f; }
            { bf16x8 kf[2][2][2];
#pragma unroll
              for (int s4 = 0; s4 < 2; ++s4) { kf[0][s4][0] = *(const LAS bf16x8*)(kb + kro[s4]); kf[0][s4][1] = *(const LAS bf16x8*)(kb + kro[s4] + 4096); }
#pragma unroll
              for (int g = 0; g < 4; ++g) {
                  if (g + 1 < 4) {
#pragma unroll
                      for (int s4 = 0; s4 < 2; ++s4) { const int s_ = (g + 1) * 2 + s4; kf[(g + 1) & 1][s4][0] = *(const LAS bf16x8*)(kb + kro[s_ & 3] + (s_ >> 2) * 8192); kf[(g + 1) & 1][s4][1] = *(const LAS bf16x8*)(kb + kro[s_ & 3] + (s_ >> 2) * 8192 + 4096); } }
                  __builtin_amdgcn_sched_barrier(0);
#pragma unroll
                  for (int s4 = 0; s4 < 2; ++s4) { p0 = __builtin_amdgcn_mfma_f32_32x32x16_bf16(kf[g & 1][s4][0], qf[g * 2 + s4], p0, 0, 0, 0); p1 = __builtin_amdgcn_mfma_f32_32x32x16_bf16(kf[g & 1][s4][1], qf[g * 2 + s4], p1, 0, 0, 0); }
                  __builtin_amdgcn_sched_barrier(0); } }
            float mx = p0[0];
#pragma unroll
            for (int r = 1; r < 16; ++r) mx = fmaxf(mx, p0[r]);
#pragma unroll
            for (int r = 0; r < 16; ++r) mx = fmaxf(mx, p1[r]);
            mx = fmaxf(mx, __shfl_xor(mx, 32));
            const float mn = (mx > m_run + 8.0f) ? mx : m_run, alpha = __builtin_amdgcn_exp2f(m_run - mn); m_run = mn;
            float rs = 0.f;
#pragma unroll
            for (int r = 0; r < 16; ++r) { p0[r] = __builtin_amdgcn_exp2f(p0[r] - mn); p1[r] = __builtin_amdgcn_exp2f(p1[r] - mn); rs += p0[r] + p1[r]; }
            l_run = l_run * alpha + rs;
            if (__builtin_amdgcn_ballot_w64(alpha != 1.0f) != 0ull) {
#pragma unroll
                for (int d = 0; d < 4; ++d)
#pragma unroll
                    for (int r = 0; r < 16; ++r) o[d][r] *= alpha;
            }
            u32x4 pw[4];
#pragma unroll
            for (int e = 0; e < 4; ++e) { pw[0][e] = cvtpk(p0[2 * e], p0[2 * e + 1]); pw[1][e] = cvtpk(p0[8 + 2 * e], p0[8 + 2 * e + 1]); pw[2][e] = cvtpk(p1[2 * e], p1[2 * e + 1]); pw[3][e] = cvtpk(p1[8 + 2 * e], p1[8 + 2 * e + 1]); }
#pragma unroll
            for (int d = 0; d < 4; ++d) {
                s16x4 va[4][2];
#pragma unroll
                for (int ks = 0; ks < 4; ++ks) {
                    va[ks][0] = __builtin_bit_cast(s16x4, __builtin_amdgcn_ds_read_tr16_b64_v4i16((LAS s16x4*)(vb + (d * 4 + ks) * 1024)));
                    va[ks][1] = __builtin_bit_cast(s16x4, __builtin_amdgcn_ds_read_tr16_b64_v4i16((LAS s16x4*)(vb + (d * 4 + ks) * 1024 + 512))); }
#pragma unroll
                for (int ks = 0; ks < 4; ++ks) {
                    const bf16x8 vf = (bf16x8){va[ks][0][0], va[ks][0][1], va[ks][0][2], va[ks][0][3], va[ks][1][0], va[ks][1][1], va[ks][1][2], va[ks][1][3]};
                    o[d] = __builtin_amdgcn_mfma_f32_32x32x16_bf16(vf, __builtin_bit_cast(bf16x8, pw[ks]), o[d], 0, 0, 0); }
                __builtin_amdgcn_sched_barrier(0); }
        }
        const float lt = l_run + __shfl_xor(l_run, 32);
        const float inv = __builtin_amdgcn_rcpf(lt);
        bf16_t* orow = Y + (tok0 + r32) * DM + 1536 + h * 128;
#pragma unroll
        for (int d = 0; d < 4; ++d)
#pragma unroll
            for (int j2 = 0; j2 < 2; ++j2) {
                u32x2 P0, P1;
                P0.x = cvtpk(o[d][8 * j2] * inv, o[d][8 * j2 + 1] * inv); P0.y = cvtpk(o[d][8 * j2 + 2] * inv, o[d][8 * j2 + 3] * inv);
                P1.x = cvtpk(o[d][8 * j2 + 4] * inv, o[d][8 * j2 + 5] * inv); P1.y = cvtpk(o[d][8 * j2 + 6] * inv, o[d][8 * j2 + 7] * inv);
                const unsigned sx = hi ? P0.x : P1.x, sy = hi ? P0.y : P1.y;
                const unsigned rx = (unsigned)__shfl_xor((int)sx, 32), ry = (unsigned)__shfl_xor((int)sy, 32);
                u32x4 w;
                if (hi == 0) { w.x = P0.x; w.y = P0.y; w.z = rx; w.w = ry; } else { w.x = rx; w.y = ry; w.z = P1.x; w.w = P1.y; }
                *(u32x4*)(orow + 32 * d + 16 * j2 + 8 * hi) = w;
            }
    }
    asm volatile("s_waitcnt lgkmcnt(0)" ::: "memory"); __builtin_amdgcn_s_barrier(); asm volatile("" ::: "memory");
}

constexpr int NPH = 9;
__global__ void __launch_bounds__(512, 2) fwd_kernel(Args args) {
    extern __shared__ __attribute__((aligned(16))) unsigned char lds_raw[];
    LAS unsigned char* lds = (LAS unsigned char*)lds_raw;
    const int tid = threadIdx.x, lane = tid & 63, wave = __builtin_amdgcn_readfirstlane(tid >> 6);
    const int G = gridDim.x, bx = blockIdx.x;
    const int gw = bx * 8 + wave, NGW = G * 8;
    unsigned char* ws = args.ws;
    const float* x = (const float*)args.in[0]; const float* mem = (const float*)args.in[1]; const int* positions = (const int*)args.in[2];
    const float* attn_norm_g = (const float*)args.in[3]; const float* w_in = (const float*)args.in[4];
    const float* swa_q_norm_g = (const float*)args.in[5]; const float* swa_k_norm_g = (const float*)args.in[6]; const float* swa_sinks = (const float*)args.in[7];
    const float* mla_cq_norm_g = (const float*)args.in[8]; const float* mla_ckv_norm_g = (const float*)args.in[9];
    const float* w_uq = (const float*)args.in[10]; const float* w_ukv = (const float*)args.in[11];
    const float* mla_qn_norm_g = (const float*)args.in[12]; const float* mla_qr_norm_g = (const float*)args.in[13];
    const float* mla_kn_norm_g = (const float*)args.in[14]; const float* mla_kr_norm_g = (const float*)args.in[15];
    const float* mem_norm_g = (const float*)args.in[16]; const float* w_mem_kv = (const float*)args.in[17];
    const float* mem_q_norm_g = (const float*)args.in[18]; const float* mem_k_norm_g = (const float*)args.in[19];
    const float* w_out = (const float*)args.in[20]; const float* ffn_norm_g = (const float*)args.in[21];
    const float* w_gate = (const float*)args.in[22]; const float* w_up = (const float*)args.in[23]; const float* w_down = (const float*)args.in[24];
    float* out = args.out;
    unsigned* ctl = (unsigned*)(ws + WS_CTL); float* ssq = (float*)(ws + WS_SSQ); float* ssq_cq = ssq + MTOK; float* ssq_ckv = ssq + 2 * MTOK; float* xrms = (float*)(ws + WS_XRMS); float* ginv = (float*)(ws + WS_GINV);
    bf16_t* WIN = (bf16_t*)(ws + WS_WIN); bf16_t* WUQKV = (bf16_t*)(ws + WS_WUQKV); bf16_t* WMEM = (bf16_t*)(ws + WS_WMEM); bf16_t* WOUT = (bf16_t*)(ws + WS_WOUT);
    bf16_t* WGU = (bf16_t*)(ws + WS_WGU); bf16_t* WDN = (bf16_t*)(ws + WS_WDN);
    bf16_t* XN = (bf16_t*)(ws + WS_XN); bf16_t* HB = XN; bf16_t* Y = (bf16_t*)(ws + WS_Y); bf16_t* MEMN = (bf16_t*)(ws + WS_MEMN); bf16_t* KVM = (bf16_t*)(ws + WS_KVM);
    float* KVMP = (float*)(ws + WS_KVMP); bf16_t* PROJ = (bf16_t*)(ws + WS_PROJ); bf16_t* QKVB = (bf16_t*)(ws + WS_QKVB); bf16_t* ACT = (bf16_t*)(ws + WS_ACT);
    const int lo = args.lo, hi = args.hi;
    cg::grid_group grid = cg::this_grid();
    volatile LAS unsigned* MISC = (volatile LAS unsigned*)(lds + MISC_OFF);
    if (tid < 64) MISC[tid] = 0u;
    __syncthreads();
    XcdBarrier bar; bar.bar = ctl + CW_BAR; bar.x = 0; bar.st = MISC + 8;
    if (hi - lo > 1) bar = xcd_barrier_post(ctl + CW_BAR, MISC + 8);
    if (hi > 1000) grid.sync();
#define IN(k) (lo <= (k) && (k) < hi)
#define SEAM(k) do { if ((k) + 1 < hi) xcd_barrier(bar); } while (0)

    if (IN(0)) {
        LAS unsigned* scr = (LAS unsigned*)(lds + wave * 16384);
        constexpr int I_IN = (DM / 64) * (INW / 64), I_UQ = (512 / 64) * (768 / 64), I_UKV = (512 / 64) * (1024 / 64), I_MEM = (DM / 64) * (1024 / 64), I_OUT = (DM / 64) * (DM / 64),
                      I_G = (DM / 64) * (DFF / 64), I_DN = (DFF / 64) * (DM / 64);
        constexpr int NITEMS = I_IN + I_UQ + I_UKV + I_MEM;
        for (int it = gw; it < NITEMS; it += NGW) {
            int r = it;
            if (r < I_IN) { p0_transpose_item(w_in, DM, INW, WIN, 3, nullptr, scr, r, lane); continue; } r -= I_IN;
            if (r < I_UQ) { p0_transpose_item(w_uq, 512, 768, WUQKV, 0, mla_cq_norm_g, scr, r, lane); continue; } r -= I_UQ;
            if (r < I_UKV) { p0_transpose_item(w_ukv, 512, 1024, WUQKV + (size_t)768 * 512, 0, mla_ckv_norm_g, scr, r, lane); continue; } r -= I_UKV;
            p0_transpose_item(w_mem_kv, DM, 1024, WMEM, 0, nullptr, scr, r, lane, 512);
        }
        for (int i = bx * 512 + tid; i < DM; i += G * 512) ginv[i] = 1.0f / attn_norm_g[i];
        { u32x4* z = (u32x4*)(WIN + (size_t)INW * DM); const int nz = (INP - INW) * DM * 2 / 16; for (int i = bx * 512 + tid; i < nz; i += G * 512) z[i] = (u32x4){0u, 0u, 0u, 0u}; }
        for (int m = 2 * gw; m < MTOK; m += 2 * NGW) rms_row2_to_bf16(x + (size_t)m * DM, x + (size_t)(m + 1) * DM, attn_norm_g, XN + (size_t)m * DM, XN + (size_t)(m + 1) * DM, lane, xrms + m);
        for (int m = 2 * gw; m < MMEM; m += 2 * NGW) rms_row2_to_bf16(mem + (size_t)m * DM, mem + (size_t)(m + 1) * DM, mem_norm_g, MEMN + (size_t)m * INP, MEMN + (size_t)(m + 1) * INP, lane);
        SEAM(0);
    }

    if (IN(1)) {
        pg8::Gemm g{XN, WIN, DM, DM, DM, 1 << 30, 0}; pg8::StaticOrder S; S.init(MTOK, INP, G, bx);
        pg8::EpiInProj E{PROJ, ssq_cq, ssq_ckv, swa_k_norm_g, mla_kr_norm_g, positions};
        pg8::gemm_phase<pg8::EpiInProj, pg8::StaticOrder>(lds, g, S, E);
        SEAM(1);
    }

    if (IN(3)) {
        pg8::Gemm g{PROJ + C_CQ, WUQKV, INP, 512, 512, 3, 512}; pg8::UpMemOrder S; S.init(MTOK, NQKV, G, bx, MEMN, WMEM);
        pg8::EpiUpProj E{QKVB, ssq_cq, ssq_ckv, KVMP, (LAS float*)(lds + MISC_OFF + 4096), mla_kn_norm_g};
        pg8::gemm_phase<pg8::EpiUpProj, pg8::UpMemOrder>(lds, g, S, E);
        SEAM(3);
    }

    if (IN(4)) {
        for (int t = gw; t < MMEM; t += NGW) {
#pragma unroll
            for (int part = 0; part < 2; ++part) { const int col = part * 512 + 8 * lane; float f[8];
#pragma unroll
                for (int i = 0; i < 8; ++i) f[i] = 0.f;
#pragma unroll
                for (int ks = 0; ks < 4; ++ks) { const float* p = KVMP + ((size_t)ks * MMEM + t) * 1024 + col; const f32x4 a = *(const f32x4*)p, b = *(const f32x4*)(p + 4);
                    f[0] += a[0]; f[1] += a[1]; f[2] += a[2]; f[3] += a[3]; f[4] += b[0]; f[5] += b[1]; f[6] += b[2]; f[7] += b[3]; }
                if (part == 0) { float ss = 0.f;
#pragma unroll
                    for (int i = 0; i < 8; ++i) ss += f[i] * f[i];
                    const float rstd = 1.0f / sqrtf(group_sum<16>(ss) * (1.0f / 128) + EPS);
#pragma unroll
                    for (int i = 0; i < 8; ++i) f[i] = f[i] * rstd * mem_k_norm_g[8 * (lane & 15) + i]; }
                *(u32x4*)(KVM + (size_t)t * 1024 + col) = pack8(f); }
        }
        SEAM(4);
    }

    if (IN(5)) {
        LAS unsigned* uq = (LAS unsigned*)(lds + MISC_OFF);
        unsigned pref = 0u; bool have_pref = false;
        for (;;) {
            if (tid == 0) uq[0] = have_pref ? pref : atomicAdd(ctl, 1u);
            __syncthreads();
            const int u = __builtin_amdgcn_readfirstlane((int)uq[0]) + args.att_lo;
            __syncthreads();
            if (u >= args.att_hi) break;
            have_pref = false;
            const int r32 = lane & 31;
            if (u < N_MLA_UNITS) {
                const int qb = 15 - (u >> 4), bh = u & 15, b = bh >> 2, h = bh & 3;
                const size_t tok0 = (size_t)b * SEQ + 256 * qb + 32 * wave;
                const int qabs = 256 * qb + 32 * wave + r32;
                attn_unit<128, 64, 128, 1>(lds, QKVB + tok0 * NQKV + h * 192, NQKV, QKVB + (size_t)b * SEQ * NQKV + 768 + h * 256, NQKV, PROJ + (size_t)b * SEQ * INP + C_KR, INP,
                                           QKVB + (size_t)b * SEQ * NQKV + 768 + h * 256 + 128, NQKV, Y + tok0 * DM + 1024 + h * 128, DM, 0, 4 * qb + 4,
                                           qabs, (256 * qb + 32 * wave + 31) >> 6, 0, 0.f, 0.f, positions[tok0 + r32], positions, false, mla_qn_norm_g, mla_qr_norm_g);
            } else if (u < N_MLA_UNITS + N_MEM_UNITS) {
                const int v = u - N_MLA_UNITS, qq = v & 3, bh = v >> 2, b = bh >> 2, h = bh & 3;
                mem_unit(lds, PROJ, KVM, Y, mem_q_norm_g, b, h, qq);
            } else if (u >= N_ATT_UNITS) {
                if (tid == 0) pref = atomicAdd(ctl, 1u);
                have_pref = true;
                LAS unsigned* scr = (LAS unsigned*)(lds + wave * 16384);
                int lane2 = lane; asm volatile("" : "+v"(lane2));
                int r = (u - N_ATT_UNITS) * 8 + wave;
                const float* W; bf16_t* WT; int K_, N_, mode; const float* ksc = nullptr;
                if (r < CV_OUT) { W = w_out; WT = WOUT; K_ = DM; N_ = DM; mode = 0; }
                else if ((r -= CV_OUT) < CV_G) { W = w_gate; WT = WGU; K_ = DM; N_ = DFF; mode = 1; ksc = ffn_norm_g; }
                else if ((r -= CV_G) < CV_G) { W = w_up; WT = WGU; K_ = DM; N_ = DFF; mode = 2; ksc = ffn_norm_g; }
                else { r -= CV_G; W = w_down; WT = WDN; K_ = DFF; N_ = DM; mode = 0; }
                p0_transpose_item(W, K_, N_, WT, mode, ksc, scr, r, lane2);
            } else {
                const int v = u - N_MLA_UNITS - N_MEM_UNITS, kvh = v & 1, n = (v >> 1) & 31, b = v >> 6;
                swa_unit(lds, PROJ, Y, positions, swa_q_norm_g, swa_sinks, b, n, kvh);
            }
        }
        SEAM(5);
    }

    if (IN(6)) {
        pg8::Gemm g{Y, WOUT, DM, DM, DM, 1 << 30, 0}; pg8::StaticOrder S; S.init(MTOK, DM, G, bx);
        pg8::EpiOutProj E{XN, xrms, ginv, HB, ssq};
        pg8::gemm_phase<pg8::EpiOutProj, pg8::StaticOrder>(lds, g, S, E);
        SEAM(6);
    }

    if (IN(7)) {
        pg8::Gemm g{HB, WGU, DM, DM, DM, 1 << 30, 0}; pg8::StaticOrder S; S.init(MTOK, 2 * DFF, G, bx);
        pg8::EpiSwiGLU E{ACT, ssq};
        pg8::gemm_phase<pg8::EpiSwiGLU, pg8::StaticOrder>(lds, g, S, E);
        SEAM(7);
    }

    if (IN(8)) {
        pg8::Gemm g{ACT, WDN, DFF, DFF, DFF, 1 << 30, 0}; pg8::StaticOrder S; S.init(MTOK, DM, G, bx);
        pg8::EpiDown E{out, HB};
        pg8::gemm_phase<pg8::EpiDown, pg8::StaticOrder>(lds, g, S, E);
    }
#undef IN
#undef SEAM
}

extern "C" void kernel_launch(void* const* d_in, const int* in_sizes, int n_in, void* d_out, int out_size, void* d_ws, size_t ws_size, hipStream_t stream) {
    static int grid = 0;
    if (grid == 0) {
        if (n_in != 25 || out_size != MTOK * DM || ws_size < WS_END) { fprintf(stderr, "kernel_launch: unexpected shapes (n_in %d, out %d, ws %zu < %zu)\n", n_in, out_size, ws_size, (size_t)WS_END); grid = -1; return; }
        int dev = 0, cus = 0, per_cu = 0;
        hipGetDevice(&dev); hipDeviceGetAttribute(&cus, hipDeviceAttributeMultiprocessorCount, dev);
        if (hipFuncSetAttribute((const void*)fwd_kernel, hipFuncAttributeMaxDynamicSharedMemorySize, LDS_BYTES) != hipSuccess) { fprintf(stderr, "kernel_launch: hipFuncSetAttribute failed\n"); grid = -1; return; }
        if (hipOccupancyMaxActiveBlocksPerMultiprocessor(&per_cu, (const void*)fwd_kernel, 512, LDS_BYTES) != hipSuccess || per_cu < 1) { fprintf(stderr, "kernel_launch: occupancy query says %d\n", per_cu); per_cu = 1; }
        (void)hipGetLastError();
        grid = cus;
        if (grid < 32) grid = 32;
    }
    if (grid < 0) return;
    if (hipMemsetAsync((char*)d_ws + WS_CTL, 0, CTL_ZERO_BYTES, stream) != hipSuccess) { fprintf(stderr, "kernel_launch: hipMemsetAsync failed\n"); return; }
    Args a{};
    for (int i = 0; i < 25; ++i) a.in[i] = d_in[i];
    a.out = (float*)d_out; a.ws = (unsigned char*)d_ws; a.att_lo = 0; a.att_hi = N_QUEUE_UNITS;
#if N_LAUNCHES == 1
    a.lo = 0; a.hi = NPH;
    void* kargs[] = {&a};
    hipError_t e = hipLaunchCooperativeKernel((const void*)fwd_kernel, dim3(grid), dim3(512), kargs, LDS_BYTES, stream);
    if (e != hipSuccess) fprintf(stderr, "kernel_launch: cooperative launch failed: %s (grid %d)\n", hipGetErrorString(e), grid);
#else
    for (int p = 0; p < NPH; ++p) {
        a.lo = p; a.hi = p + 1;
        hipLaunchKernelGGL(fwd_kernel, dim3(grid), dim3(512), LDS_BYTES, stream, a);
#ifdef PROBE_REPEAT
        if (p == PROBE_REPEAT) { Args a2 = a;
#ifdef PROBE_ATT_LO
            a2.att_lo = PROBE_ATT_LO; a2.att_hi = PROBE_ATT_HI;
#endif
            for (int rep = 0; rep < PROBE_NREP; ++rep) { (void)hipMemsetAsync(d_ws, 0, 256, stream); hipLaunchKernelGGL(fwd_kernel, dim3(grid), dim3(512), LDS_BYTES, stream, a2); } }
#endif
    }
#endif
}
```

Before: 1.457 ms.

## Fuse KV-memory finalize into attention phase and prefetch work-queue tickets early

After: 1.419 ms. 1.03x faster.

```diff
diff --git a/kernel.hip b/kernel.hip
--- a/kernel.hip
+++ b/kernel.hip
@@ -82,7 +82,7 @@
 
 
 namespace pg8 {
-constexpr int BM = 256, BK = 64, HALF = 128, HTB = HALF * BK * 2, STAGE_BYTES = 8 * HTB, NXCD = 8, WGM = 8;
+constexpr int BM = 256, BK = 64, HALF = 128, HTB = HALF * BK * 2, STAGE_BYTES = 8 * HTB, NXCD = 8, WGM = 4;
 __host__ __device__ __forceinline__ int lds_byte(int r, int c) { const int st = (r >> 4) * 2 + (c >> 5), rr = r & 15, cc = c & 31, ob = rr * 64 + cc * 2; return st * 1024 + (ob ^ (((ob >> 9) & 1) << 5)); }
 __host__ __device__ __forceinline__ void stage_rc(int b, int& R, int& C) { const int st = b / 1024, sb = b % 1024, swz = sb ^ (((sb >> 9) & 1) << 5); R = (st >> 1) * 16 + swz / 64; C = (st & 1) * 32 + (swz % 64) / 2; }
 __host__ __device__ __forceinline__ int perm32(int rho) { const int n = rho >> 4, i = rho & 15; return 8 * (i >> 2) + 4 * n + (i & 3); }
@@ -91,12 +91,14 @@
 struct Gemm { const bf16_t* A; const bf16_t* Bt; int lda, ldb, K, a_split_pn, a_split_off; };
 
 struct StaticOrder {
-    int nM, nN, nwg, G, c;
-    __device__ void init(int M, int N, int G_, int c_) { nM = M / BM; nN = N / BM; nwg = nM * nN; G = G_; c = c_; }
+    int nM, nN, nwg, G, c, rev;
+    __device__ void init(int M, int N, int G_, int c_, int rev_ = 0) { nM = M / BM; nN = N / BM; nwg = nM * nN; G = G_; c = c_; rev = rev_; }
     __device__ bool next(int i, Unit& u) const {
         const long L = (long)i * G + c; if (L >= nwg) return false;
         int wgid = (int)L; { const int q = nwg / NXCD, r = nwg % NXCD, xcd = wgid % NXCD, off = wgid / NXCD; wgid = (xcd < r ? xcd * (q + 1) : r * (q + 1) + (xcd - r) * q) + off; }
-        const int nig = WGM * nN, gid = wgid / nig, fm = gid * WGM, gsz = (nM - fm) < WGM ? (nM - fm) : WGM;
+        const int nig = WGM * nN; int gid = wgid / nig;
+        if (rev) { const int q = nwg / NXCD, gpc = q / nig, x = gid / gpc; gid = x * gpc + (gpc - 1 - (gid - x * gpc)); }
+        const int fm = gid * WGM, gsz = (nM - fm) < WGM ? (nM - fm) : WGM;
         u.pm = fm + ((wgid % nig) % gsz); u.pn = (wgid % nig) / gsz; u.kind = 0; u.ks = 0; return true;
     }
     __device__ __forceinline__ void ptrs(const Gemm& g, const Unit& u, const char*& a, const char*& b) const {
@@ -304,14 +306,15 @@
         for (int ai = 0; ai < 2; ++ai)
 #pragma unroll
             for (int m = 0; m < 4; ++m) { const int row = row0 + ai * HALF + m * 16;
-                const float rstd = __builtin_amdgcn_rsqf(sq[ai][m] * (1.0f / DM) + EPS);
+                const float rstd = __builtin_amdgcn_rsqf(sq[ai][m] * (1.0f / DM) + EPS), c1 = -rstd * LOG2E, rstd2 = rstd * rstd;
                 float a[8];
 #pragma unroll
-                for (int n = 0; n < 2; ++n)
-#pragma unroll
-                    for (int e = 0; e < 4; ++e) { const float g = acc[ai][0][m][n][e] * rstd, up = acc[ai][1][m][n][e] * rstd;
-                        const float sg = g * __builtin_amdgcn_rcpf(1.0f + __builtin_amdgcn_exp2f(-g * LOG2E));
-                        a[n * 4 + e] = sg * up; }
+                for (int n = 0; n < 2; ++n) { const f32x4 g4 = acc[ai][0][m][n], u4 = acc[ai][1][m][n], gu = g4 * u4, t4 = g4 * c1; f32x4 r4;
+#pragma unroll
+                    for (int e = 0; e < 4; ++e) r4[e] = __builtin_amdgcn_rcpf(1.0f + __builtin_amdgcn_exp2f(t4[e]));
+                    const f32x4 o4 = gu * (r4 * rstd2);
+#pragma unroll
+                    for (int e = 0; e < 4; ++e) a[n * 4 + e] = o4[e]; }
                 *(u32x4*)(act + (size_t)row * DFF + col0) = pack8(a); }
     }
 };
@@ -375,7 +378,7 @@
 #pragma unroll
                 for (int n = 0; n < 2; ++n) acc[a][b][m][n] = (f32x4){0.f, 0.f, 0.f, 0.f};
     bf16x8 At[4][2], B0[2][2], B1[2][2];
-    float epf[Epi::NPRE > 0 ? Epi::NPRE : 1];
+    float epf[Epi::NPRE > 0 ? Epi::NPRE : 1]; int epf_pm = -1;
     const char* cA; const char* cB; S.ptrs(g, cur, cA, cB);
     PG8_STAGE(PG8_SB(0, 0), cB, voffB); PG8_STAGE(PG8_SB(0, 1), cB + hstepB, voffB); PG8_STAGE(PG8_SA(0, 0), cA, voffA); PG8_STAGE(PG8_SA(0, 1), cA + hstepA, voffA);
     if (wr == 1) PG8_BAR;
@@ -387,7 +390,7 @@
         const char* nA = cA; const char* nB = cB; if (has_next) S.ptrs(g, nxt, nA, nB);
         for (int t = 0; t < nt; t += 2) {
             const bool last = (t == nt - 2);
-            if constexpr (Epi::NPRE > 0) { if (last) E.pre(epf, cur, wr, wc, fr, fq); }
+            if constexpr (Epi::NPRE > 0) { if (last && cur.pm != epf_pm) { E.pre(epf, cur, wr, wc, fr, fq); epf_pm = cur.pm; } }
             const char* a1 = cA + (size_t)(t + 1) * kstep;
             const char* a2 = last ? nA : cA + (size_t)(t + 2) * kstep; const char* b2 = last ? nB : cB + (size_t)(t + 2) * kstep;
             const char* a3 = a2 + kstep; const char* b3 = b2 + kstep;
@@ -442,7 +445,7 @@
 __device__ __forceinline__ unsigned xb_ld(unsigned* p)              { return __hip_atomic_load(p, __ATOMIC_RELAXED, __HIP_MEMORY_SCOPE_AGENT); }
 __device__ __forceinline__ unsigned xb_add(unsigned* p, unsigned v) { return __hip_atomic_fetch_add(p, v, __ATOMIC_RELAXED, __HIP_MEMORY_SCOPE_AGENT); }
 __device__ __forceinline__ unsigned xb_xcc_id() { return (unsigned)__builtin_amdgcn_s_getreg((3 << 11) | 20) & 0xFu; }
-#define XB_SPIN(cond, bar) do { unsigned _sp = 0; while (cond) { __builtin_amdgcn_s_sleep(1); \
+#define XB_SPIN(cond, bar) do { unsigned _sp = 0; while (cond) { __builtin_amdgcn_s_sleep(8); \
     if ((++_sp & 255u) == 0u) { if (xb_ld(&(bar)[XB_TMO])) break; if (_sp > XB_SPIN_CAP) { atomicAdd(&(bar)[XB_TMO], 1u); break; } } } } while (0)
 struct XcdBarrier { unsigned* bar; unsigned x; volatile LAS unsigned* st; };
 __device__ __forceinline__ XcdBarrier xcd_barrier_post(unsigned* bar, volatile LAS unsigned* st) {
@@ -450,18 +453,18 @@
     if (threadIdx.x == 0) (void)xb_add(&bar[XB_XCNT(b.x)], 1u);
     return b;
 }
-__device__ __forceinline__ void xcd_barrier_complete(unsigned* bar, unsigned x, unsigned& nloc, unsigned& nx) {
+__device__ __forceinline__ void xcd_barrier_complete(unsigned* bar, unsigned x, unsigned& nloc, unsigned& nx, unsigned& uni) {
     const unsigned G = gridDim.x * gridDim.y * gridDim.z;
-    unsigned sum, cnt, mine, sp = 0u;
+    unsigned sum, cnt, mine, n32, sp = 0u;
     for (;;) {
-        sum = 0u; cnt = 0u; mine = 0u;
-#pragma unroll
-        for (unsigned j = 0; j < 16; ++j) { const unsigned c = xb_ld(&bar[XB_XCNT(j)]); sum += c; cnt += (c > 0u) ? 1u : 0u; mine = (j == x) ? c : mine; }
+        sum = 0u; cnt = 0u; mine = 0u; n32 = 0u;
+#pragma unroll
+        for (unsigned j = 0; j < 16; ++j) { const unsigned c = xb_ld(&bar[XB_XCNT(j)]); sum += c; cnt += (c > 0u) ? 1u : 0u; n32 += (c == 32u && j < 8u) ? 1u : 0u; mine = (j == x) ? c : mine; }
         if (sum == G) break;
         __builtin_amdgcn_s_sleep(1);
         if ((++sp & 255u) == 0u) { if (xb_ld(&bar[XB_TMO])) break; if (sp > XB_SPIN_CAP) { atomicAdd(&bar[XB_TMO], 1u); break; } }
     }
-    nloc = mine > 0u ? mine : 1u; nx = cnt > 0u ? cnt : 1u;
+    nloc = mine > 0u ? mine : 1u; nx = cnt > 0u ? cnt : 1u; uni = (cnt == 8u && n32 == 8u) ? 1u : 0u;
 }
 __device__ __forceinline__ void xcd_barrier(const XcdBarrier& b) {
     asm volatile("s_waitcnt vmcnt(0)" ::: "memory");
@@ -470,9 +473,10 @@
         unsigned* bar = b.bar;
         __builtin_amdgcn_s_waitcnt(0);
         unsigned nloc = b.st[0], nx = b.st[1];
-        if (nloc == 0u) { xcd_barrier_complete(bar, b.x, nloc, nx); b.st[0] = nloc; b.st[1] = nx; }
+        if (nloc == 0u) { unsigned uni; xcd_barrier_complete(bar, b.x, nloc, nx, uni); b.st[0] = nloc; b.st[1] = nx; b.st[3] = uni; }
         const unsigned old = xb_add(&bar[XB_XSUB(b.x)], 1u);
         const unsigned gen = old / nloc;
+        b.st[2] = old - gen * nloc;
         if (old + 1u == (gen + 1u) * nloc) {
             __builtin_amdgcn_fence(__ATOMIC_RELEASE, "agent");
             asm volatile("s_waitcnt vmcnt(0)" ::: "memory");
@@ -499,7 +503,7 @@
     const int lr = lane >> 4, lc = (lane & 15) * 4;
     f32x4 va[8], vb[8];
 #pragma unroll
-    for (int i = 0; i < 8; ++i) { const int kp = lr + 4 * i; const float* p = W + (size_t)(k0 + 2 * kp) * N + n0 + lc; va[i] = *(const f32x4*)p; vb[i] = *(const f32x4*)(p + N); }
+    for (int i = 0; i < 8; ++i) { const int kp = lr + 4 * i; const float* p = W + (size_t)(k0 + 2 * kp) * N + n0 + lc; va[i] = __builtin_nontemporal_load((const f32x4*)p); vb[i] = __builtin_nontemporal_load((const f32x4*)(p + N)); }
 #pragma unroll
     for (int i = 0; i < 8; ++i) { const int kp = lr + 4 * i;
         if (kscale) { const float s0 = kscale[k0 + 2 * kp], s1 = kscale[k0 + 2 * kp + 1]; va[i] = va[i] * s0; vb[i] = vb[i] * s1; }
@@ -521,7 +525,7 @@
     const f32x4* xa = (const f32x4*)xrow0 + lane; const f32x4* xb = (const f32x4*)xrow1 + lane; const f32x4* gr = (const f32x4*)g + lane;
     f32x4 va[8], vb[8]; float sa = 0.f, sb = 0.f;
 #pragma unroll
-    for (int j = 0; j < 8; ++j) { va[j] = xa[64 * j]; vb[j] = xb[64 * j]; }
+    for (int j = 0; j < 8; ++j) { va[j] = __builtin_nontemporal_load(xa + 64 * j); vb[j] = __builtin_nontemporal_load(xb + 64 * j); }
 #pragma unroll
     for (int j = 0; j < 8; ++j) { sa += (va[j].x * va[j].x + va[j].y * va[j].y) + (va[j].z * va[j].z + va[j].w * va[j].w); sb += (vb[j].x * vb[j].x + vb[j].y * vb[j].y) + (vb[j].z * vb[j].z + vb[j].w * vb[j].w); }
     const float qa = sqrtf(group_sum<64>(sa) * (1.0f / DM) + EPS), qb = sqrtf(group_sum<64>(sb) * (1.0f / DM) + EPS);
@@ -580,7 +584,7 @@
 __device__ __forceinline__ void attn_unit(LAS unsigned char* lds, const bf16_t* qw, int q_ld, const bf16_t* k0, int ld0, const bf16_t* k1, int ld1, const bf16_t* vp, int ldv,
                                           bf16_t* ow, int o_ld, int t_begin, int t_end,
                                           int qabs  , int wave_tmax  , int wave_tmin,
-                                          float slope2, float sink2, int pos_q, const int* posk_g  , bool first_block, const float* qg0, const float* qg1) {
+                                          float slope2, float sink2, int pos_q, const int* posk_g  , bool first_block, const float* qg0, const float* qg1, unsigned* qctl, unsigned& pref) {
     constexpr int DQK = D0 + D1, NKC = DQK / 8, KBYTES = DQK * 128, VBYTES = DV * 128, TBYTES = KBYTES + VBYTES, KI = NKC / 8, VI = DV / 64  , NS = DQK / 16, NDB = DV / 32;
     constexpr int NDMA = KI + VI;
     static_assert(3 * TBYTES + 1024 <= RING_BYTES, "attention LDS");
@@ -702,6 +706,7 @@
     }
 #undef AT_STEP
     __builtin_amdgcn_s_setprio(0);
+    if (tid == 0) pref = atomicAdd(qctl, 1u);
 #undef AT_KRD
 #undef AT_KMM
 #undef AT_VRD
@@ -728,7 +733,7 @@
 }
 
 
-__device__ __forceinline__ void swa_unit(LAS unsigned char* lds, const bf16_t* PROJ, bf16_t* Y, const int* positions, const float* qg, const float* sinks, int b, int n, int kvh) {
+__device__ __forceinline__ void swa_unit(LAS unsigned char* lds, const bf16_t* PROJ, bf16_t* Y, const int* positions, const float* qg, const float* sinks, int b, int n, int kvh, unsigned* qctl, unsigned& pref) {
     int tid_ = threadIdx.x; asm volatile("" : "+v"(tid_));
     asm volatile("" : "+s"(qg), "+s"(sinks));
     const int tid = tid_, lane = tid & 63, wid = __builtin_amdgcn_readfirstlane(tid >> 6), r32 = lane & 31, hi = lane >> 5, w4 = wid & 3;
@@ -761,6 +766,7 @@
       for (int s = 0; s < 4; ++s) qn[s] = *(const bf16x8*)(qw + (size_t)r32 * INP + 16 * s + 8 * hi); }
 #pragma unroll 1
     for (int hp = 0; hp < 4; ++hp) {
+        if (hp == 3 && tid == 0) pref = atomicAdd(qctl, 1u);
         const int head = kvh * 8 + hp * 2 + (wid >> 2);
         bf16x8 qf[4];
 #pragma unroll
@@ -877,7 +883,40 @@
 }
 
 
-__device__ __forceinline__ void mem_unit(LAS unsigned char* lds, const bf16_t* PROJ, const bf16_t* KVM, bf16_t* Y, const float* qg, int b, int h, int qq) {
+__device__ __forceinline__ void kvm_finalize_bh(const float* KVMP, bf16_t* KVM, const float* gk, int b, int h, int tid_) {
+    int tid = tid_; asm volatile("" : "+v"(tid));
+    const int lane = tid & 63, w = tid >> 6, sub = lane >> 5, kv = (lane >> 4) & 1, l16 = lane & 15;
+    const int col = kv * 512 + h * 128 + 8 * l16;
+    float gg[8];
+#pragma unroll
+    for (int i = 0; i < 8; ++i) gg[i] = gk[8 * l16 + i];
+#pragma unroll 1
+    for (int bt = 0; bt < 4; ++bt) {
+        f32x4 ld[4][4][2];
+#pragma unroll
+        for (int j = 0; j < 4; ++j) { const int t = b * MEML + w * 32 + (bt * 4 + j) * 2 + sub;
+#pragma unroll
+            for (int ks = 0; ks < 4; ++ks) { const float* p = KVMP + ((size_t)ks * MMEM + t) * 1024 + col; ld[j][ks][0] = *(const f32x4*)p; ld[j][ks][1] = *(const f32x4*)(p + 4); } }
+#pragma unroll
+        for (int j = 0; j < 4; ++j) { const int t = b * MEML + w * 32 + (bt * 4 + j) * 2 + sub; float f[8];
+#pragma unroll
+            for (int i = 0; i < 8; ++i) f[i] = 0.f;
+#pragma unroll
+            for (int ks = 0; ks < 4; ++ks) { const f32x4 a = ld[j][ks][0], c = ld[j][ks][1];
+                f[0] += a[0]; f[1] += a[1]; f[2] += a[2]; f[3] += a[3]; f[4] += c[0]; f[5] += c[1]; f[6] += c[2]; f[7] += c[3]; }
+            float ss = 0.f;
+#pragma unroll
+            for (int i = 0; i < 8; ++i) ss += f[i] * f[i];
+            const float rstd = 1.0f / sqrtf(group_sum<16>(ss) * (1.0f / 128) + EPS);
+#pragma unroll
+            for (int i = 0; i < 8; ++i) f[i] = kv ? f[i] : f[i] * rstd * gg[i];
+            *(u32x4*)(KVM + (size_t)t * 1024 + col) = pack8(f); }
+    }
+    asm volatile("s_waitcnt vmcnt(0)" ::: "memory");
+    __syncthreads();
+}
+
+__device__ __forceinline__ void mem_unit(LAS unsigned char* lds, const bf16_t* PROJ, const bf16_t* KVM, bf16_t* Y, const float* qg, int b, int h, int qq, unsigned* qctl, unsigned& pref) {
     int tid_ = threadIdx.x; asm volatile("" : "+v"(tid_));
     asm volatile("" : "+s"(qg));
     const int tid = tid_, lane = tid & 63, wid = __builtin_amdgcn_readfirstlane(tid >> 6), r32 = lane & 31, hi = lane >> 5;
@@ -902,6 +941,7 @@
       for (int s = 0; s < 8; ++s) qn[s] = *(const bf16x8*)(qw + (size_t)r32 * INP + 16 * s + 8 * hi); }
 #pragma unroll 1
     for (int pass = 0; pass < 4; ++pass) {
+        if (pass == 3 && tid == 0) pref = atomicAdd(qctl, 1u);
         const size_t tok0 = (size_t)b * SEQ + 256 * (4 * qq + pass) + 32 * wid;
         bf16x8 qf[8];
 #pragma unroll
@@ -1058,31 +1098,17 @@
         SEAM(3);
     }
 
-    if (IN(4)) {
-        for (int t = gw; t < MMEM; t += NGW) {
-#pragma unroll
-            for (int part = 0; part < 2; ++part) { const int col = part * 512 + 8 * lane; float f[8];
-#pragma unroll
-                for (int i = 0; i < 8; ++i) f[i] = 0.f;
-#pragma unroll
-                for (int ks = 0; ks < 4; ++ks) { const float* p = KVMP + ((size_t)ks * MMEM + t) * 1024 + col; const f32x4 a = *(const f32x4*)p, b = *(const f32x4*)(p + 4);
-                    f[0] += a[0]; f[1] += a[1]; f[2] += a[2]; f[3] += a[3]; f[4] += b[0]; f[5] += b[1]; f[6] += b[2]; f[7] += b[3]; }
-                if (part == 0) { float ss = 0.f;
-#pragma unroll
-                    for (int i = 0; i < 8; ++i) ss += f[i] * f[i];
-                    const float rstd = 1.0f / sqrtf(group_sum<16>(ss) * (1.0f / 128) + EPS);
-#pragma unroll
-                    for (int i = 0; i < 8; ++i) f[i] = f[i] * rstd * mem_k_norm_g[8 * (lane & 15) + i]; }
-                *(u32x4*)(KVM + (size_t)t * 1024 + col) = pack8(f); }
-        }
-        SEAM(4);
-    }
 
     if (IN(5)) {
         LAS unsigned* uq = (LAS unsigned*)(lds + MISC_OFF);
         unsigned pref = 0u; bool have_pref = false;
+        const bool rank_first = (hi - lo > 1) && args.att_lo == 0 && G == N_MLA_UNITS && MISC[8 + 3] == 1u;
+        const int qoff = rank_first ? N_MLA_UNITS : 0;
+        bool first_static = rank_first;
+        if (rank_first) { const unsigned i = MISC[8 + 2], j = bar.x & 7u; pref = (i >> 1) * 16u + j + 8u * (i & 1u); have_pref = true; }
         for (;;) {
-            if (tid == 0) uq[0] = have_pref ? pref : atomicAdd(ctl, 1u);
+            if (tid == 0) uq[0] = have_pref ? pref + (first_static ? 0u : (unsigned)qoff) : (unsigned)qoff + atomicAdd(ctl, 1u);
+            first_static = false;
             __syncthreads();
             const int u = __builtin_amdgcn_readfirstlane((int)uq[0]) + args.att_lo;
             __syncthreads();
@@ -1095,13 +1121,12 @@
                 const int qabs = 256 * qb + 32 * wave + r32;
                 attn_unit<128, 64, 128, 1>(lds, QKVB + tok0 * NQKV + h * 192, NQKV, QKVB + (size_t)b * SEQ * NQKV + 768 + h * 256, NQKV, PROJ + (size_t)b * SEQ * INP + C_KR, INP,
                                            QKVB + (size_t)b * SEQ * NQKV + 768 + h * 256 + 128, NQKV, Y + tok0 * DM + 1024 + h * 128, DM, 0, 4 * qb + 4,
-                                           qabs, (256 * qb + 32 * wave + 31) >> 6, 0, 0.f, 0.f, positions[tok0 + r32], positions, false, mla_qn_norm_g, mla_qr_norm_g);
+                                           qabs, (256 * qb + 32 * wave + 31) >> 6, 0, 0.f, 0.f, positions[tok0 + r32], positions, false, mla_qn_norm_g, mla_qr_norm_g, ctl, pref); have_pref = true;
             } else if (u < N_MLA_UNITS + N_MEM_UNITS) {
                 const int v = u - N_MLA_UNITS, qq = v & 3, bh = v >> 2, b = bh >> 2, h = bh & 3;
-                mem_unit(lds, PROJ, KVM, Y, mem_q_norm_g, b, h, qq);
+                kvm_finalize_bh(KVMP, KVM, mem_k_norm_g, b, h, tid);
+                mem_unit(lds, PROJ, KVM, Y, mem_q_norm_g, b, h, qq, ctl, pref); have_pref = true;
             } else if (u >= N_ATT_UNITS) {
-                if (tid == 0) pref = atomicAdd(ctl, 1u);
-                have_pref = true;
                 LAS unsigned* scr = (LAS unsigned*)(lds + wave * 16384);
                 int lane2 = lane; asm volatile("" : "+v"(lane2));
                 int r = (u - N_ATT_UNITS) * 8 + wave;
@@ -1113,7 +1138,7 @@
                 p0_transpose_item(W, K_, N_, WT, mode, ksc, scr, r, lane2);
             } else {
                 const int v = u - N_MLA_UNITS - N_MEM_UNITS, kvh = v & 1, n = (v >> 1) & 31, b = v >> 6;
-                swa_unit(lds, PROJ, Y, positions, swa_q_norm_g, swa_sinks, b, n, kvh);
+                swa_unit(lds, PROJ, Y, positions, swa_q_norm_g, swa_sinks, b, n, kvh, ctl, pref); have_pref = true;
             }
         }
         SEAM(5);
@@ -1134,7 +1159,7 @@
     }
 
     if (IN(8)) {
-        pg8::Gemm g{ACT, WDN, DFF, DFF, DFF, 1 << 30, 0}; pg8::StaticOrder S; S.init(MTOK, DM, G, bx);
+        pg8::Gemm g{ACT, WDN, DFF, DFF, DFF, 1 << 30, 0}; pg8::StaticOrder S; S.init(MTOK, DM, G, bx, 1);
         pg8::EpiDown E{out, HB};
         pg8::gemm_phase<pg8::EpiDown, pg8::StaticOrder>(lds, g, S, E);
     }
```
